# Kernel optimization log

Measured on AMD Instinct MI355X. Metric: run time of the kernel, lower is better.

## Reference

```python
"""One inference step of a hybrid conditioned decoder trunk (DEPTH layers + final RMSNorm), run for a prompt group and a sample group that share every weight.

Layer 2i  : macaron FFN/2 -> [GLA heads || multi-scale pooling groups] (one input proj, one output proj) -> FFN/2
Layer 2i+1: macaron FFN/2 -> [MLA heads || Conformer conv channels]    (one input proj, one output proj) -> FFN/2
Every sub-layer: RMSNorm, adaLN shift/scale from silu(c) @ W + b, gated residual (FFNs additionally weighted 1/2).

Inputs: x_prompt (BATCH,SEQ,D), x_sample (DEC_BATCH,DEC_SEQ,D),
  state_gla (N_EVEN,DEC_BATCH,GLA_HEADS,GLA_DK,GLA_DV), state_pool (N_EVEN,DEC_BATCH,POOL_HIST,POOL_WIDTH),
  cache_ckv (N_ODD,N_POOL,PAGE_SIZE,MLA_KV_RANK), cache_krope (N_ODD,N_POOL,PAGE_SIZE,MLA_ROPE),
  state_conv (N_ODD,DEC_BATCH,CONV_HIST,CONV_CH), page_table (DEC_BATCH,PAST_LEN//PAGE_SIZE) int32,
  c_prompt (BATCH,D), c_sample (DEC_BATCH,D), then weights.
Returns (y_prompt (BATCH,SEQ,D), y_sample (DEC_BATCH,DEC_SEQ,D),
  gla_prompt (N_EVEN,BATCH,4,64,128), gla_sample (N_EVEN,DEC_BATCH,4,64,128),
  pool_prompt (N_EVEN,BATCH,15,512), pool_sample (N_EVEN,DEC_BATCH,15,512),
  ckv_prompt (N_ODD,BATCH,SEQ,256), ckv_sample (N_ODD,DEC_BATCH,DEC_SEQ,256),
  krope_prompt (N_ODD,BATCH,SEQ,32), krope_sample (N_ODD,DEC_BATCH,DEC_SEQ,32),
  conv_prompt (N_ODD,BATCH,30,512), conv_sample (N_ODD,DEC_BATCH,30,512)).
ckv/krope rows are per-token rows in the layout of one slot of the paged pool.
"""
import jax, jax.numpy as jnp
from jax import lax
import numpy as np

D_MODEL = 1024
BATCH = 2
SEQ = 8192
DEPTH = 2
DEC_BATCH = 128
DEC_SEQ = 4
PAST_LEN = 8192
PAGE_SIZE = 128

N_EVEN = (DEPTH + 1) // 2
N_ODD = DEPTH // 2
N_MOD = 9
EPS = 1e-6
NEG = -1e30
GLA_HEADS = 4
GLA_DK = D_MODEL // 16
GLA_DV = D_MODEL // 8
GLA_GATE_RANK = 16
GLA_TAU = 16.0
GLA_CHUNK = 64
POOL_WINDOWS = (2, 4, 8, 16)
POOL_GROUP = D_MODEL // 8
POOL_WIDTH = len(POOL_WINDOWS) * POOL_GROUP
POOL_HIST = max(POOL_WINDOWS) - 1
MLA_HEADS = 8
MLA_Q_RANK = 3 * D_MODEL // 8
MLA_KV_RANK = D_MODEL // 4
MLA_NOPE = D_MODEL // 16
MLA_ROPE = D_MODEL // 32
MLA_V = D_MODEL // 16
MLA_SCALE = (MLA_NOPE + MLA_ROPE) ** -0.5
ROPE_BASE = 10000.0
Q_BLOCK = 128
CONV_WIDTH = 31
CONV_CH = D_MODEL // 2
CONV_HIST = CONV_WIDTH - 1
D_FF = 2816
EV_IN_SIZES = (GLA_HEADS * GLA_DK, GLA_HEADS * GLA_DK, GLA_HEADS * GLA_DV, GLA_HEADS * GLA_DV, GLA_GATE_RANK, POOL_WIDTH)
EV_IN = sum(EV_IN_SIZES)
EV_OUT = GLA_HEADS * GLA_DV + POOL_WIDTH
OD_IN_SIZES = (MLA_Q_RANK, MLA_KV_RANK, MLA_ROPE, 2 * CONV_CH)
OD_IN = sum(OD_IN_SIZES)
OD_OUT = MLA_HEADS * MLA_V + CONV_CH


def split_cols(z, sizes):
    idx = np.cumsum(sizes)[:-1].tolist()
    return jnp.split(z, idx, axis=-1)


def rmsnorm(x, g):
    xf = x.astype(jnp.float32)
    y = xf * lax.rsqrt(jnp.mean(xf * xf, axis=-1, keepdims=True) + EPS)
    return (y * g.astype(jnp.float32)).astype(x.dtype)


def layernorm(x, g, b):
    xf = x.astype(jnp.float32)
    mu = jnp.mean(xf, axis=-1, keepdims=True)
    var = jnp.mean(jnp.square(xf - mu), axis=-1, keepdims=True)
    y = (xf - mu) * lax.rsqrt(var + EPS)
    return (y * g.astype(jnp.float32) + b.astype(jnp.float32)).astype(x.dtype)


def rope(x, pos):
    half = x.shape[-1] // 2
    freqs = ROPE_BASE ** (-jnp.arange(half, dtype=jnp.float32) / half)
    ang = pos.astype(jnp.float32)[:, None] * freqs[None, :]
    shape = (pos.shape[0],) + (1,) * (x.ndim - 3) + (half,)
    cos = jnp.cos(ang).reshape(shape)
    sin = jnp.sin(ang).reshape(shape)
    xf = x.astype(jnp.float32)
    x1, x2 = xf[..., :half], xf[..., half:]
    return jnp.concatenate([x1 * cos - x2 * sin, x2 * cos + x1 * sin], axis=-1).astype(x.dtype)


def modulate(x, g, shift, scale):
    return rmsnorm(x, g) * (1.0 + scale[:, None, :]) + shift[:, None, :]


def swiglu(h, w1, w3, w2):
    return (jax.nn.silu(h @ w1) * (h @ w3)) @ w2


def gla_recurrence(q, k, v, log_a, s0):
    '''Gated linear attention S_t = diag(a_t) S_{t-1} + k_t^T v_t, o_t = q_t S_t, in chunk form (exact per token).
    q, k, log_a: (B,T,H,DK); v: (B,T,H,DV); s0: (B,H,DK,DV).'''
    B, T, H, _ = q.shape
    DV = v.shape[-1]
    C = GLA_CHUNK if T % GLA_CHUNK == 0 else T
    n = T // C

    def chunks(t):
        return t.astype(jnp.float32).reshape(B, n, C, H, t.shape[-1]).transpose(1, 0, 3, 2, 4)

    causal = jnp.tril(jnp.ones((C, C), dtype=bool))

    def step(S, inp):
        qc, kc, vc, ac = inp
        b = jnp.cumsum(ac, axis=2)
        b_last = b[:, :, -1:, :]
        qi = qc * jnp.exp(b)
        ki = kc * jnp.exp(-b)
        att = jnp.where(causal, jnp.einsum('bhtk,bhsk->bhts', qi, ki), 0.0)
        o = jnp.einsum('bhtk,bhkv->bhtv', qi, S) + jnp.einsum('bhts,bhsv->bhtv', att, vc)
        S = jnp.exp(b_last)[:, :, 0, :, None] * S + jnp.einsum('bhsk,bhsv->bhkv', kc * jnp.exp(b_last - b), vc)
        return S, o

    S, o = lax.scan(step, s0.astype(jnp.float32), (chunks(q), chunks(k), chunks(v), chunks(log_a)))
    o = o.transpose(1, 0, 3, 2, 4).reshape(B, T, H, DV)
    return o.astype(v.dtype), S.astype(s0.dtype)


def pool_mix(u, hist, p0, pool_w, pool_scale):
    '''Causal multi-scale pooling: group g takes the trailing mean over POOL_WINDOWS[g] positions (cumsum form), minus the token.
    u: (B,T,POOL_WIDTH); hist: (B,POOL_HIST,POOL_WIDTH) previous rows (zeros before position 0).'''
    B, T, _ = u.shape
    L = POOL_HIST
    full = jnp.concatenate([hist, u], axis=1)
    cs = jnp.cumsum(full.astype(jnp.float32), axis=1)
    cs = jnp.concatenate([jnp.zeros((B, 1, POOL_WIDTH), jnp.float32), cs], axis=1)
    t = jnp.arange(T)
    means = []
    for g, w in enumerate(POOL_WINDOWS):
        sl = slice(g * POOL_GROUP, (g + 1) * POOL_GROUP)
        win = cs[:, L + 1:, sl] - cs[:, L + 1 - w:L + 1 - w + T, sl]
        cnt = jnp.minimum(p0 + t + 1, w).astype(jnp.float32)
        means.append(win / cnt[None, :, None])
    pooled = jnp.concatenate(means, axis=-1).astype(u.dtype) - u
    mixed = jnp.einsum('btgc,gcd->btgd', pooled.reshape(B, T, len(POOL_WINDOWS), POOL_GROUP), pool_w)
    return mixed.reshape(B, T, POOL_WIDTH) * pool_scale, full[:, -L:]


def even_mixer(h, s0, hist, p0, w_in, gate_w2, gate_b, out_norm, pool_w, pool_scale, w_out):
    B, T, _ = h.shape
    q, k, v, r, g_low, u = split_cols(h @ w_in, EV_IN_SIZES)
    log_a = jax.nn.log_sigmoid((g_low @ gate_w2 + gate_b).astype(jnp.float32)) / GLA_TAU
    hd = lambda t, d: t.reshape(B, T, GLA_HEADS, d)
    o, S = gla_recurrence(hd(q, GLA_DK) * (GLA_DK ** -0.5), hd(k, GLA_DK), hd(v, GLA_DV), hd(log_a, GLA_DK), s0)
    o = rmsnorm(o, out_norm.reshape(GLA_HEADS, GLA_DV)).reshape(B, T, GLA_HEADS * GLA_DV) * jax.nn.silu(r)
    pooled, hist_new = pool_mix(u, hist, p0, pool_w, pool_scale)
    y = jnp.concatenate([o, pooled], axis=-1) @ w_out
    return y, S, hist_new


def mla_scores(q_lat, q_rope, ckv, kr):
    s = jnp.einsum('bqhr,bkr->bhqk', q_lat, ckv, preferred_element_type=jnp.float32)
    s = s + jnp.einsum('bqhd,bkd->bhqk', q_rope, kr, preferred_element_type=jnp.float32)
    return s * MLA_SCALE


def mla_prompt(q_lat, q_rope, ckv, kr):
    B, T, H, R = q_lat.shape
    blk = Q_BLOCK if T % Q_BLOCK == 0 else T
    nb = T // blk
    kpos = jnp.arange(T)

    def one(args):
        ql, qr, qpos = args
        s = mla_scores(ql, qr, ckv, kr)
        s = jnp.where(kpos[None, :] <= qpos[:, None], s, NEG)
        p = jax.nn.softmax(s, axis=-1).astype(ckv.dtype)
        return jnp.einsum('bhqk,bkr->bqhr', p, ckv)

    to_blocks = lambda t: t.reshape((B, nb, blk) + t.shape[2:]).swapaxes(0, 1)
    out = lax.map(one, (to_blocks(q_lat), to_blocks(q_rope), kpos.reshape(nb, blk)))
    return out.swapaxes(0, 1).reshape(B, T, H, R)


def mla_sample(q_lat, q_rope, ckv, kr, past_ckv, past_kr):
    T = q_lat.shape[1]
    P = past_ckv.shape[1]
    s_past = mla_scores(q_lat, q_rope, past_ckv, past_kr)
    s_new = mla_scores(q_lat, q_rope, ckv, kr)
    s_new = jnp.where(jnp.tril(jnp.ones((T, T), dtype=bool)), s_new, NEG)
    p = jax.nn.softmax(jnp.concatenate([s_past, s_new], axis=-1), axis=-1).astype(ckv.dtype)
    return (jnp.einsum('bhqk,bkr->bqhr', p[..., :P], past_ckv)
            + jnp.einsum('bhqk,bkr->bqhr', p[..., P:], ckv))


def odd_mixer(h, conv_hist, p0, past, w_in, q_norm, w_uq, kv_norm, w_uk, w_uv,
              conv_w, conv_b, conv_norm_g, conv_norm_b, w_out):
    B, T, _ = h.shape
    cq, ckv_raw, kr_raw, glu = split_cols(h @ w_in, OD_IN_SIZES)
    pos = p0 + jnp.arange(T)
    q = (rmsnorm(cq, q_norm) @ w_uq).reshape(B, T, MLA_HEADS, MLA_NOPE + MLA_ROPE)
    q_nope, q_rope = q[..., :MLA_NOPE], rope(q[..., MLA_NOPE:], pos)
    q_lat = jnp.einsum('bthd,rhd->bthr', q_nope, w_uk)
    ckv = rmsnorm(ckv_raw, kv_norm)
    kr = rope(kr_raw, pos)
    if past is None:
        lat = mla_prompt(q_lat, q_rope, ckv, kr)
    else:
        lat = mla_sample(q_lat, q_rope, ckv, kr, past[0], past[1])
    attn = jnp.einsum('bthr,rhv->bthv', lat, w_uv).reshape(B, T, MLA_HEADS * MLA_V)
    a, gt = jnp.split(glu, 2, axis=-1)
    u = a * jax.nn.sigmoid(gt)
    full = jnp.concatenate([conv_hist, u], axis=1)
    cv = lax.conv_general_dilated(full, conv_w[:, None, :], window_strides=(1,), padding='VALID',
                                  dimension_numbers=('NWC', 'WIO', 'NWC'), feature_group_count=CONV_CH)
    cv = jax.nn.silu(layernorm(cv + conv_b, conv_norm_g, conv_norm_b))
    y = jnp.concatenate([attn, cv], axis=-1) @ w_out
    return y, ckv, kr, full[:, -CONV_HIST:]


def forward(x, c, p0, gla_init, pool_init, conv_init, mla_past, p):
    B = x.shape[0]
    new_gla, new_pool, new_ckv, new_kr, new_conv = [], [], [], [], []
    for layer in range(DEPTH):
        mod = (jax.nn.silu(c) @ p['ada_w'][layer] + p['ada_b'][layer]).reshape(B, N_MOD, D_MODEL)
        h = modulate(x, p['norm_g'][layer, 0], mod[:, 0], mod[:, 1])
        x = x + 0.5 * mod[:, 2][:, None, :] * swiglu(h, p['ffn_w1'][layer, 0], p['ffn_w3'][layer, 0], p['ffn_w2'][layer, 0])
        h = modulate(x, p['norm_g'][layer, 1], mod[:, 3], mod[:, 4])
        i = layer // 2
        if layer % 2 == 0:
            y, S, hist = even_mixer(h, gla_init[i], pool_init[i], p0, p['ev_w_in'][i], p['ev_gate_w2'][i], p['ev_gate_b'][i],
                                    p['ev_out_norm'][i], p['ev_pool_w'][i], p['ev_pool_scale'][i], p['ev_w_out'][i])
            new_gla.append(S)
            new_pool.append(hist)
        else:
            past = None if mla_past is None else mla_past[i]
            y, ckv, kr, chist = odd_mixer(h, conv_init[i], p0, past, p['od_w_in'][i], p['od_q_norm'][i], p['od_w_uq'][i],
                                          p['od_kv_norm'][i], p['od_w_uk'][i], p['od_w_uv'][i], p['od_conv_w'][i],
                                          p['od_conv_b'][i], p['od_conv_norm_g'][i], p['od_conv_norm_b'][i], p['od_w_out'][i])
            new_ckv.append(ckv)
            new_kr.append(kr)
            new_conv.append(chist)
        x = x + mod[:, 5][:, None, :] * y
        h = modulate(x, p['norm_g'][layer, 2], mod[:, 6], mod[:, 7])
        x = x + 0.5 * mod[:, 8][:, None, :] * swiglu(h, p['ffn_w1'][layer, 1], p['ffn_w3'][layer, 1], p['ffn_w2'][layer, 1])
    y = rmsnorm(x, p['final_norm'])
    return (y, jnp.stack(new_gla), jnp.stack(new_pool), jnp.stack(new_ckv), jnp.stack(new_kr), jnp.stack(new_conv))


def setup_inputs(seed: int = 0) -> dict:
    key = jax.random.key(seed)
    ks = iter(jax.random.split(key, 64))
    nrm = lambda shape, s: jax.random.normal(next(ks), shape, jnp.float32) * s
    D = D_MODEL
    n_pages = PAST_LEN // PAGE_SIZE
    n_used = DEC_BATCH * n_pages
    n_pool = (5 * n_used + 3) // 4
    x_prompt = nrm((BATCH, SEQ, D), 1.0)
    x_sample = nrm((DEC_BATCH, DEC_SEQ, D), 1.0)
    state_gla = nrm((N_EVEN, DEC_BATCH, GLA_HEADS, GLA_DK, GLA_DV), 0.5)
    state_pool = nrm((N_EVEN, DEC_BATCH, POOL_HIST, POOL_WIDTH), 1.0)
    cache_ckv = nrm((N_ODD, n_pool, PAGE_SIZE, MLA_KV_RANK), 1.0)
    cache_krope = nrm((N_ODD, n_pool, PAGE_SIZE, MLA_ROPE), 1.0)
    state_conv = nrm((N_ODD, DEC_BATCH, CONV_HIST, CONV_CH), 0.5)
    page_table = jax.random.permutation(next(ks), n_pool)[:n_used].astype(jnp.int32).reshape(DEC_BATCH, n_pages)
    c_prompt = nrm((BATCH, D), 1.0)
    c_sample = nrm((DEC_BATCH, D), 1.0)
    return {
        'x_prompt': x_prompt, 'x_sample': x_sample,
        'state_gla': state_gla, 'state_pool': state_pool,
        'cache_ckv': cache_ckv, 'cache_krope': cache_krope, 'state_conv': state_conv,
        'page_table': page_table, 'c_prompt': c_prompt, 'c_sample': c_sample,
        'ada_w': nrm((DEPTH, D, N_MOD * D), D ** -0.5),
        'ada_b': nrm((DEPTH, N_MOD * D), 0.02),
        'norm_g': 1.0 + nrm((DEPTH, 3, D), 0.02),
        'ffn_w1': nrm((DEPTH, 2, D, D_FF), D ** -0.5),
        'ffn_w3': nrm((DEPTH, 2, D, D_FF), D ** -0.5),
        'ffn_w2': nrm((DEPTH, 2, D_FF, D), D_FF ** -0.5),
        'ev_w_in': nrm((N_EVEN, D, EV_IN), D ** -0.5),
        'ev_gate_w2': nrm((N_EVEN, GLA_GATE_RANK, GLA_HEADS * GLA_DK), GLA_GATE_RANK ** -0.5),
        'ev_gate_b': nrm((N_EVEN, GLA_HEADS * GLA_DK), 0.02),
        'ev_out_norm': 1.0 + nrm((N_EVEN, GLA_HEADS * GLA_DV), 0.02),
        'ev_pool_w': nrm((N_EVEN, len(POOL_WINDOWS), POOL_GROUP, POOL_GROUP), POOL_GROUP ** -0.5),
        'ev_pool_scale': 1.0 + nrm((N_EVEN, POOL_WIDTH), 0.1),
        'ev_w_out': nrm((N_EVEN, EV_OUT, D), EV_OUT ** -0.5),
        'od_w_in': nrm((N_ODD, D, OD_IN), D ** -0.5),
        'od_q_norm': 1.0 + nrm((N_ODD, MLA_Q_RANK), 0.02),
        'od_w_uq': nrm((N_ODD, MLA_Q_RANK, MLA_HEADS * (MLA_NOPE + MLA_ROPE)), MLA_Q_RANK ** -0.5),
        'od_kv_norm': 1.0 + nrm((N_ODD, MLA_KV_RANK), 0.02),
        'od_w_uk': nrm((N_ODD, MLA_KV_RANK, MLA_HEADS, MLA_NOPE), MLA_KV_RANK ** -0.5),
        'od_w_uv': nrm((N_ODD, MLA_KV_RANK, MLA_HEADS, MLA_V), MLA_KV_RANK ** -0.5),
        'od_conv_w': nrm((N_ODD, CONV_WIDTH, CONV_CH), CONV_WIDTH ** -0.5),
        'od_conv_b': nrm((N_ODD, CONV_CH), 0.02),
        'od_conv_norm_g': 1.0 + nrm((N_ODD, CONV_CH), 0.02),
        'od_conv_norm_b': nrm((N_ODD, CONV_CH), 0.02),
        'od_w_out': nrm((N_ODD, OD_OUT, D), OD_OUT ** -0.5),
        'final_norm': 1.0 + nrm((D,), 0.02),
    }


def reference(x_prompt, x_sample, state_gla, state_pool, cache_ckv, cache_krope, state_conv, page_table,
              c_prompt, c_sample, ada_w, ada_b, norm_g, ffn_w1, ffn_w3, ffn_w2,
              ev_w_in, ev_gate_w2, ev_gate_b, ev_out_norm, ev_pool_w, ev_pool_scale, ev_w_out,
              od_w_in, od_q_norm, od_w_uq, od_kv_norm, od_w_uk, od_w_uv, od_conv_w, od_conv_b,
              od_conv_norm_g, od_conv_norm_b, od_w_out, final_norm):
    p = dict(ada_w=ada_w, ada_b=ada_b, norm_g=norm_g, ffn_w1=ffn_w1, ffn_w3=ffn_w3, ffn_w2=ffn_w2,
             ev_w_in=ev_w_in, ev_gate_w2=ev_gate_w2, ev_gate_b=ev_gate_b, ev_out_norm=ev_out_norm,
             ev_pool_w=ev_pool_w, ev_pool_scale=ev_pool_scale, ev_w_out=ev_w_out,
             od_w_in=od_w_in, od_q_norm=od_q_norm, od_w_uq=od_w_uq, od_kv_norm=od_kv_norm,
             od_w_uk=od_w_uk, od_w_uv=od_w_uv, od_conv_w=od_conv_w, od_conv_b=od_conv_b,
             od_conv_norm_g=od_conv_norm_g, od_conv_norm_b=od_conv_norm_b, od_w_out=od_w_out,
             final_norm=final_norm)
    B = x_prompt.shape[0]
    DB = x_sample.shape[0]
    dt = x_prompt.dtype
    gla0 = jnp.zeros((N_EVEN, B, GLA_HEADS, GLA_DK, GLA_DV), state_gla.dtype)
    pool0 = jnp.zeros((N_EVEN, B, POOL_HIST, POOL_WIDTH), dt)
    conv0 = jnp.zeros((N_ODD, B, CONV_HIST, CONV_CH), dt)
    y_prompt, gla_p, pool_p, ckv_p, kr_p, conv_p = forward(x_prompt, c_prompt, 0, gla0, pool0, conv0, None, p)
    past_len = page_table.shape[1] * cache_ckv.shape[2]
    mla_past = [(cache_ckv[i, page_table].reshape(DB, past_len, MLA_KV_RANK),
                 cache_krope[i, page_table].reshape(DB, past_len, MLA_ROPE)) for i in range(N_ODD)]
    y_sample, gla_s, pool_s, ckv_s, kr_s, conv_s = forward(x_sample, c_sample, past_len, state_gla, state_pool,
                                                           state_conv, mla_past, p)
    return (y_prompt, y_sample, gla_p, gla_s, pool_p, pool_s, ckv_p, ckv_s, kr_p, kr_s, conv_p, conv_s)
```

## Files before the change

kernel.hip:

```cpp
#include <hip/hip_runtime.h>
#include <cstdio>
#include <cstdint>
#define GAS __attribute__((address_space(1)))
#define LAS __attribute__((address_space(3)))
constexpr int DM = 1024, MP = 16384, MS = 512, MT = MP + MS, TP = 8192, NBAT = 130, FF = 2816;
constexpr int MODLD = 18432;
constexpr int ZE = 2304, ZO = 1792;
constexpr float QSCALE = 0.10206207261596577f * 1.4426950408889634f;
__device__ __forceinline__ int bidx(int row) { return row < MP ? (row >> 13) : 2 + ((row - MP) >> 2); }
__device__ __forceinline__ int posof(int row) { return row < MP ? (row & (TP - 1)) : TP + ((row - MP) & 3); }
__device__ __forceinline__ float bf2f(unsigned short b) { return __uint_as_float(((unsigned)b) << 16); }
__device__ __forceinline__ unsigned f2bf(float f) { unsigned u = __builtin_bit_cast(unsigned, f); return (u + 0x7fffu + ((u >> 16) & 1u)) >> 16; }
__device__ __forceinline__ unsigned pk2(float lo, float hi) { return f2bf(lo) | (f2bf(hi) << 16); }
__device__ __forceinline__ float sigmoidf_(float x) { return 1.0f / (1.0f + __expf(-x)); }
__device__ __forceinline__ float siluf_(float x) { return x / (1.0f + __expf(-x)); }
namespace pg8 {
#define PG8_LAS __attribute__((address_space(3)))
typedef unsigned short bf16_t;
typedef short bf16x8 __attribute__((ext_vector_type(8)));
typedef float f32x4 __attribute__((ext_vector_type(4)));
typedef unsigned u32x4 __attribute__((ext_vector_type(4)));
constexpr int BM = 256, BK = 64, HALF = 128, HTB = HALF * BK * 2  , STAGE_BYTES = 8 * HTB, NXCD = 8, WGM = 8;

__host__ __device__ __forceinline__ int lds_byte(int r, int c) { const int st = (r >> 4) * 2 + (c >> 5), rr = r & 15, cc = c & 31, ob = rr * 64 + cc * 2; return st * 1024 + (ob ^ (((ob >> 9) & 1) << 5)); }
__host__ __device__ __forceinline__ void stage_rc(int b, int& R, int& C) { const int st = b / 1024, sb = b % 1024, swz = sb ^ (((sb >> 9) & 1) << 5); R = (st >> 1) * 16 + swz / 64; C = (st & 1) * 32 + (swz % 64) / 2; }
__host__ __device__ __forceinline__ int perm32(int rho) { const int n = rho >> 4, i = rho & 15; return 8 * (i >> 2) + 4 * n + (i & 3); }

struct Unit { int pm, pn, koff; };
struct Gemm { const bf16_t* A; const bf16_t* Bt; int M, N, K, lda, ldb; };

struct StaticOrder {
    int nM, nN, nwg, G, c;
    __host__ __device__ void init(int M, int N, int G_, int c_) { nM = M / BM; nN = N / BM; nwg = nM * nN; G = G_; c = c_; }
    __host__ __device__ bool next(int i, Unit& u) const {
        const long L = (long)i * G + c; if (L >= nwg) return false;
        int wgid = (int)L; { const int q = nwg / NXCD, r = nwg % NXCD, xcd = wgid % NXCD, off = wgid / NXCD; wgid = (xcd < r ? xcd * (q + 1) : r * (q + 1) + (xcd - r) * q) + off; }
        const int nig = WGM * nN, gid = wgid / nig, fm = gid * WGM, gsz = (nM - fm) < WGM ? (nM - fm) : WGM;
        u.pm = fm + ((wgid % nig) % gsz); u.pn = (wgid % nig) / gsz; u.koff = 0; return true;
    }
    __device__ __forceinline__ void a_ready(const Unit&) const {}
    __device__ __forceinline__ void done(const Unit&) const {}
};
struct SplitKOrder {
    int pm0, nP, nN, nch, kc, G, c;
    __device__ bool next(int i, Unit& u) const { const int j = i * G + c; if (j >= nP * nN * nch) return false; const int ch = j % nch, t = j / nch; u.pn = t % nN; u.pm = pm0 + t / nN; u.koff = ch * kc; return true; }
    __device__ __forceinline__ void a_ready(const Unit&) const {}
    __device__ __forceinline__ void done(const Unit&) const {}
};

__device__ __forceinline__ unsigned cvt_pk_bf16(float lo, float hi) { unsigned r; asm volatile("v_cvt_pk_bf16_f32 %0, %1, %2" : "=v"(r) : "v"(lo), "v"(hi)); return r; }

struct EpiPlain {
    static constexpr bool PERM = true, AFTER_DRAIN = false;
    bf16_t* O; int ldc;
    __device__ __forceinline__ void operator()(const f32x4 (&acc)[2][2][4][2], const Unit& u, int wr, int wc, int fr, int fq) const {
        const int row0 = u.pm * BM + wr * 64 + fr, col0 = u.pn * BM + wc * 32 + 8 * fq;
#pragma unroll
        for (int ai = 0; ai < 2; ++ai)
#pragma unroll
            for (int m = 0; m < 4; ++m) { bf16_t* rowp = O + (size_t)(row0 + ai * HALF + m * 16) * ldc + col0;
#pragma unroll
                for (int bj = 0; bj < 2; ++bj) { const f32x4 v0 = acc[ai][bj][m][0], v1 = acc[ai][bj][m][1];
                    u32x4 w; w.x = cvt_pk_bf16(v0[0], v0[1]); w.y = cvt_pk_bf16(v0[2], v0[3]); w.z = cvt_pk_bf16(v1[0], v1[1]); w.w = cvt_pk_bf16(v1[2], v1[3]);
                    *(u32x4*)(rowp + bj * HALF) = w; } }
    }
};
struct EpiSwiglu {
    static constexpr bool PERM = true, AFTER_DRAIN = false;
    bf16_t* O; int ldc;
    __device__ __forceinline__ void operator()(const f32x4 (&acc)[2][2][4][2], const Unit& u, int wr, int wc, int fr, int fq) const {
        const int row0 = u.pm * BM + wr * 64 + fr, col0 = u.pn * HALF + wc * 32 + 8 * fq;
#pragma unroll
        for (int ai = 0; ai < 2; ++ai)
#pragma unroll
            for (int m = 0; m < 4; ++m) { bf16_t* rowp = O + (size_t)(row0 + ai * HALF + m * 16) * ldc + col0;
                float o[8];
#pragma unroll
                for (int n = 0; n < 2; ++n)
#pragma unroll
                    for (int e = 0; e < 4; ++e) { const float g = acc[ai][0][m][n][e], uu = acc[ai][1][m][n][e]; o[n * 4 + e] = siluf_(g) * uu; }
                u32x4 w; w.x = cvt_pk_bf16(o[0], o[1]); w.y = cvt_pk_bf16(o[2], o[3]); w.z = cvt_pk_bf16(o[4], o[5]); w.w = cvt_pk_bf16(o[6], o[7]);
                *(u32x4*)rowp = w; }
    }
};
struct EpiRes {
    static constexpr bool PERM = false, AFTER_DRAIN = false;
    const float* bp; const float* bs; float* out; const float* gate; float coef;
    __device__ __forceinline__ void operator()(const f32x4 (&acc)[2][2][4][2], const Unit& u, int wr, int wc, int fr, int fq) const {
#pragma unroll
        for (int ai = 0; ai < 2; ++ai)
#pragma unroll
            for (int m = 0; m < 4; ++m) { const int row = u.pm * BM + ai * HALF + wr * 64 + m * 16 + fr; const int b = bidx(row);
                const float* base = (row < MP ? bp : bs) + (size_t)row * DM; const float* gr = gate + (size_t)b * MODLD; float* orow = out + (size_t)row * DM;
#pragma unroll
                for (int bj = 0; bj < 2; ++bj)
#pragma unroll
                    for (int n = 0; n < 2; ++n) { const int col = u.pn * BM + bj * HALF + wc * 32 + n * 16 + 4 * fq;
                        const f32x4 xin = *(const f32x4*)(base + col), g = *(const f32x4*)(gr + col);
                        *(f32x4*)(orow + col) = xin + (g * coef) * acc[ai][bj][m][n]; } }
    }
};
struct EpiPartial {
    static constexpr bool PERM = false, AFTER_DRAIN = false;
    float* slab;
    __device__ __forceinline__ void operator()(const f32x4 (&acc)[2][2][4][2], const Unit& u, int wr, int wc, int fr, int fq) const {
        float* sb = slab + (size_t)(u.koff >> 8) * (MS * DM);
#pragma unroll
        for (int ai = 0; ai < 2; ++ai)
#pragma unroll
            for (int m = 0; m < 4; ++m) { const int row = u.pm * BM + ai * HALF + wr * 64 + m * 16 + fr - MP; float* orow = sb + (size_t)row * DM;
#pragma unroll
                for (int bj = 0; bj < 2; ++bj)
#pragma unroll
                    for (int n = 0; n < 2; ++n) { const int col = u.pn * BM + bj * HALF + wc * 32 + n * 16 + 4 * fq; *(f32x4*)(orow + col) = acc[ai][bj][m][n]; } }
    }
};
struct EpiMod {
    static constexpr bool PERM = false, AFTER_DRAIN = false;
    float* out; const float* bias;
    __device__ __forceinline__ void operator()(const f32x4 (&acc)[2][2][4][2], const Unit& u, int wr, int wc, int fr, int fq) const {
#pragma unroll
        for (int ai = 0; ai < 2; ++ai)
#pragma unroll
            for (int m = 0; m < 4; ++m) { const int row = u.pm * BM + ai * HALF + wr * 64 + m * 16 + fr; float* orow = out + (size_t)row * MODLD;
#pragma unroll
                for (int bj = 0; bj < 2; ++bj)
#pragma unroll
                    for (int n = 0; n < 2; ++n) { const int col = u.pn * BM + bj * HALF + wc * 32 + n * 16 + 4 * fq;
                        *(f32x4*)(orow + col) = acc[ai][bj][m][n] + *(const f32x4*)(bias + col); } }
    }
};
struct EpiQ {
    static constexpr bool PERM = false, AFTER_DRAIN = false;
    bf16_t* O; const float* rt;
    __device__ __forceinline__ void operator()(const f32x4 (&acc)[2][2][4][2], const Unit& u, int wr, int wc, int fr, int fq) const {
        typedef unsigned u32x2 __attribute__((ext_vector_type(2)));
#pragma unroll
        for (int ai = 0; ai < 2; ++ai)
#pragma unroll
            for (int m = 0; m < 4; ++m) { const int row = u.pm * BM + ai * HALF + wr * 64 + m * 16 + fr; const int pos = posof(row);
                const float* rtp = rt + (size_t)pos * 32 + 8 * fq;
#pragma unroll
                for (int bj = 0; bj < 2; ++bj) { const int gc0 = u.pn * BM + bj * HALF + wc * 32; const bool isrope = (gc0 % 96) == 64;
                    f32x4 v0 = acc[ai][bj][m][0] * QSCALE, v1 = acc[ai][bj][m][1] * QSCALE;
                    if (isrope) { const f32x4 cs0 = *(const f32x4*)(rtp), cs1 = *(const f32x4*)(rtp + 4);
                        const float c[4] = {cs0[0], cs0[2], cs1[0], cs1[2]}, s[4] = {cs0[1], cs0[3], cs1[1], cs1[3]};
                        f32x4 a, b;
#pragma unroll
                        for (int e = 0; e < 4; ++e) { a[e] = v0[e] * c[e] - v1[e] * s[e]; b[e] = v1[e] * c[e] + v0[e] * s[e]; }
                        v0 = a; v1 = b; }
                    bf16_t* p = O + (size_t)row * 768 + gc0 + 4 * fq;
                    u32x2 w0; w0.x = cvt_pk_bf16(v0[0], v0[1]); w0.y = cvt_pk_bf16(v0[2], v0[3]); *(u32x2*)p = w0;
                    u32x2 w1; w1.x = cvt_pk_bf16(v1[0], v1[1]); w1.y = cvt_pk_bf16(v1[2], v1[3]); *(u32x2*)(p + 16) = w1; }
                asm volatile("" ::: "memory"); }
    }
};

template <class Epi, class Sched, bool ALIGN_EPI = false, bool SP2 = false>
__device__ __forceinline__ void gemm_phase(PG8_LAS unsigned char* lds, const Gemm g, const Sched& S, const Epi& E) {
    int tid = threadIdx.x; asm volatile("" : "+v"(tid));
    const int wid = __builtin_amdgcn_readfirstlane(tid >> 6), lane = tid & 63, wr = wid >> 2, wc = wid & 3, fr = lane & 15, fq = lane >> 4;
    const int K = g.K, nt = K / BK;
    unsigned voffA[2], voffB[2];
#pragma unroll
    for (int i = 0; i < 2; ++i) { int R, C; stage_rc(tid * 16 + i * 8192, R, C); const int Rb = Epi::PERM ? ((R & ~31) + perm32(R & 31)) : R;
        voffA[i] = (unsigned)(R * g.lda + C) * 2u; voffB[i] = (unsigned)(Rb * g.ldb + C) * 2u; }
    const size_t kstep = (size_t)(BK * 2);
    const int lda = g.lda, ldb = g.ldb;
    const size_t hstepA = (size_t)HALF * lda * 2, hstepB = (size_t)HALF * ldb * 2;
    const size_t tstepA = 2 * hstepA, tstepB = 2 * hstepB;
    const unsigned ldsw = (unsigned)wid * 1024u;
    const int aoff = lds_byte(wr * 64 + fr, fq * 8), boff = lds_byte(wc * 32 + fr, fq * 8);
#define PG8_SA(b, h) (((b) * 2 + (h)) * HTB)
#define PG8_SB(b, h) ((4 + (b) * 2 + (h)) * HTB)
#define PG8_STAGE(bufoff, gbase, voff) do { _Pragma("unroll") for (int _i = 0; _i < 2; ++_i) \
        __builtin_amdgcn_global_load_lds((const unsigned*)((const char*)(gbase) + (voff)[_i]), (PG8_LAS unsigned*)(lds + (bufoff) + ldsw + _i * 8192), 16, 0, 0); } while (0)
#define PG8_LDA(dst, b, h) do { _Pragma("unroll") for (int m = 0; m < 4; ++m) _Pragma("unroll") for (int k = 0; k < 2; ++k) dst[m][k] = *(const PG8_LAS bf16x8*)(lds + PG8_SA(b, h) + aoff + m * 2048 + k * 1024); } while (0)
#define PG8_LDB(dst, b, h) do { _Pragma("unroll") for (int n = 0; n < 2; ++n) _Pragma("unroll") for (int k = 0; k < 2; ++k) dst[n][k] = *(const PG8_LAS bf16x8*)(lds + PG8_SB(b, h) + boff + n * 2048 + k * 1024); } while (0)
#define PG8_MMA(ai, bj, At, Bt) do { __builtin_amdgcn_s_setprio(1); _Pragma("unroll") for (int m = 0; m < 4; ++m) _Pragma("unroll") for (int n = 0; n < 2; ++n) _Pragma("unroll") for (int k = 0; k < 2; ++k) \
        acc[ai][bj][m][n] = __builtin_amdgcn_mfma_f32_16x16x32_bf16(Bt[n][k], At[m][k], acc[ai][bj][m][n], 0, 0, 0); __builtin_amdgcn_s_setprio(0); } while (0)
#define PG8_WAIT_V(n) asm volatile("s_waitcnt vmcnt(" #n ")" ::: "memory")
#define PG8_WAIT_L(n) asm volatile("s_waitcnt lgkmcnt(" #n ")" ::: "memory")
#define PG8_BAR __builtin_amdgcn_s_barrier()
#define PG8_SCHED __builtin_amdgcn_sched_barrier(0)
    Unit cur, nxt; int ui = 0;
    if (!S.next(0, cur)) return;
    f32x4 acc[2][2][4][2];
#pragma unroll
    for (int a = 0; a < 2; ++a)
#pragma unroll
        for (int b = 0; b < 2; ++b)
#pragma unroll
            for (int m = 0; m < 4; ++m)
#pragma unroll
                for (int n = 0; n < 2; ++n) acc[a][b][m][n] = (f32x4){0.f, 0.f, 0.f, 0.f};
    bf16x8 At[4][2], B0[2][2], B1[2][2];
    const char* cA = (const char*)g.A + (size_t)cur.pm * tstepA + (size_t)cur.koff * 2; const char* cB = (const char*)g.Bt + (size_t)cur.pn * tstepB + (size_t)cur.koff * 2;
    S.a_ready(cur);
    if constexpr (SP2) {
        PG8_STAGE(PG8_SB(0, 0), cB, voffB); PG8_STAGE(PG8_SB(0, 1), cB + hstepB, voffB); PG8_STAGE(PG8_SA(0, 0), cA, voffA); PG8_STAGE(PG8_SA(0, 1), cA + hstepA, voffA);
        if (wr == 1) PG8_BAR;
        PG8_WAIT_V(2); PG8_BAR;
        PG8_STAGE(PG8_SB(1, 0), cB + kstep, voffB); PG8_STAGE(PG8_SA(1, 0), cA + kstep, voffA); PG8_STAGE(PG8_SB(1, 1), cB + hstepB + kstep, voffB);
        PG8_WAIT_V(6); PG8_BAR;
    } else {
        PG8_STAGE(PG8_SB(0, 0), cB, voffB); PG8_STAGE(PG8_SA(0, 0), cA, voffA); PG8_STAGE(PG8_SB(0, 1), cB + hstepB, voffB); PG8_STAGE(PG8_SA(0, 1), cA + hstepA, voffA);
        if (wr == 1) PG8_BAR;
        PG8_WAIT_V(4); PG8_BAR;
        PG8_STAGE(PG8_SB(1, 0), cB + kstep, voffB); PG8_STAGE(PG8_SA(1, 0), cA + kstep, voffA); PG8_STAGE(PG8_SB(1, 1), cB + hstepB + kstep, voffB);
        PG8_WAIT_V(6); PG8_BAR;
    }
    for (;;) {
        const bool has_next = S.next(ui + 1, nxt);
        const char* nA = has_next ? (const char*)g.A + (size_t)nxt.pm * tstepA + (size_t)nxt.koff * 2 : cA; const char* nB = has_next ? (const char*)g.Bt + (size_t)nxt.pn * tstepB + (size_t)nxt.koff * 2 : cB;
        for (int t = 0; t < nt; t += 2) {
            const bool last = (t == nt - 2);
            const char* a1 = cA + (size_t)(t + 1) * kstep;
            const char* a2 = last ? nA : cA + (size_t)(t + 2) * kstep; const char* b2 = last ? nB : cB + (size_t)(t + 2) * kstep;
            const char* a3 = a2 + kstep; const char* b3 = b2 + kstep;
            if (last && has_next) S.a_ready(nxt);
            if constexpr (SP2) {
            PG8_LDB(B0, 0, 0); PG8_LDB(B1, 0, 1); PG8_SCHED; PG8_LDA(At, 0, 0); PG8_STAGE(PG8_SA(1, 1), a1 + hstepA, voffA);
            PG8_WAIT_V(8); PG8_WAIT_L(0); PG8_BAR; PG8_MMA(0, 0, At, B0); PG8_MMA(0, 1, At, B1); PG8_BAR; PG8_SCHED;
            PG8_LDA(At, 0, 1); PG8_STAGE(PG8_SB(0, 0), b2, voffB); PG8_STAGE(PG8_SB(0, 1), b2 + hstepB, voffB); PG8_STAGE(PG8_SA(0, 0), a2, voffA);
            PG8_WAIT_V(8); PG8_WAIT_L(0); PG8_BAR; PG8_MMA(1, 0, At, B0); PG8_MMA(1, 1, At, B1); PG8_BAR; PG8_SCHED;
            PG8_LDB(B0, 1, 0); PG8_LDB(B1, 1, 1); PG8_SCHED; PG8_LDA(At, 1, 0); PG8_STAGE(PG8_SA(0, 1), a2 + hstepA, voffA);
            PG8_WAIT_V(8); PG8_WAIT_L(0); PG8_BAR; PG8_MMA(0, 0, At, B0); PG8_MMA(0, 1, At, B1); PG8_BAR; PG8_SCHED;
            PG8_LDA(At, 1, 1); PG8_STAGE(PG8_SB(1, 0), b3, voffB); PG8_STAGE(PG8_SB(1, 1), b3 + hstepB, voffB); PG8_STAGE(PG8_SA(1, 0), a3, voffA);
            PG8_WAIT_V(8); PG8_WAIT_L(0); PG8_BAR; PG8_MMA(1, 0, At, B0); PG8_MMA(1, 1, At, B1); PG8_BAR; PG8_SCHED;
            } else {
            PG8_LDB(B0, 0, 0); PG8_SCHED; PG8_LDA(At, 0, 0); PG8_STAGE(PG8_SA(1, 1), a1 + hstepA, voffA);
            PG8_WAIT_L(8); PG8_BAR; PG8_WAIT_L(0); PG8_MMA(0, 0, At, B0); PG8_BAR; PG8_SCHED;
            PG8_LDB(B1, 0, 1); PG8_STAGE(PG8_SB(0, 0), b2, voffB);
            PG8_BAR; PG8_WAIT_L(0); PG8_MMA(0, 1, At, B1); PG8_BAR;
            PG8_LDA(At, 0, 1); PG8_STAGE(PG8_SA(0, 0), a2, voffA);
            PG8_BAR; PG8_WAIT_L(0); PG8_MMA(1, 0, At, B0); PG8_BAR; PG8_SCHED;
            PG8_STAGE(PG8_SB(0, 1), b2 + hstepB, voffB);
            PG8_WAIT_V(6); PG8_BAR; PG8_MMA(1, 1, At, B1); PG8_BAR;
            PG8_LDB(B0, 1, 0); PG8_SCHED; PG8_LDA(At, 1, 0); PG8_STAGE(PG8_SA(0, 1), a2 + hstepA, voffA);
            PG8_WAIT_L(8); PG8_BAR; PG8_WAIT_L(0); PG8_MMA(0, 0, At, B0); PG8_BAR; PG8_SCHED;
            PG8_LDB(B1, 1, 1); PG8_STAGE(PG8_SB(1, 0), b3, voffB);
            PG8_BAR; PG8_WAIT_L(0); PG8_MMA(0, 1, At, B1); PG8_BAR;
            PG8_LDA(At, 1, 1); PG8_STAGE(PG8_SA(1, 0), a3, voffA);
            PG8_BAR; PG8_WAIT_L(0); PG8_MMA(1, 0, At, B0); PG8_BAR; PG8_SCHED;
            PG8_STAGE(PG8_SB(1, 1), b3 + hstepB, voffB);
            PG8_WAIT_V(6); PG8_BAR; PG8_MMA(1, 1, At, B1); PG8_BAR;
            }
        }
        if constexpr (ALIGN_EPI) { if (wr == 0) PG8_BAR; }
        if constexpr (!Epi::AFTER_DRAIN) { E(acc, cur, wr, wc, fr, fq); S.done(cur); }
        if (!has_next) break;
#pragma unroll
        for (int a = 0; a < 2; ++a)
#pragma unroll
            for (int b = 0; b < 2; ++b)
#pragma unroll
                for (int m = 0; m < 4; ++m)
#pragma unroll
                    for (int n = 0; n < 2; ++n) acc[a][b][m][n] = (f32x4){0.f, 0.f, 0.f, 0.f};
        cur = nxt; cA = nA; cB = nB; ++ui;
        if constexpr (ALIGN_EPI) { if (wr == 1) PG8_BAR; }
    }
    PG8_WAIT_V(0);
    if constexpr (!ALIGN_EPI) { if (wr == 0) PG8_BAR; }
    PG8_BAR;
    if constexpr (Epi::AFTER_DRAIN) { E.fused(acc, cur, wr, wc, fr, fq, lds, wid, lane); S.done(cur); }
#undef PG8_SA
#undef PG8_SB
#undef PG8_STAGE
#undef PG8_LDA
#undef PG8_LDB
#undef PG8_MMA
#undef PG8_WAIT_V
#undef PG8_WAIT_L
#undef PG8_BAR
#undef PG8_SCHED
}
}
constexpr size_t MiB = 1u << 20;
constexpr size_t WS_CTL = 0, CTL_ZERO_BYTES = 1 * MiB;
constexpr size_t WS_W13T = 2 * MiB, W13T_STRIDE = 11 * MiB;
constexpr size_t WS_W2T = 46 * MiB, W2T_STRIDE = 5767168;
constexpr size_t WS_EVIN = 68 * MiB, WS_EVOUT = 73 * MiB, WS_ODIN = 75 * MiB, WS_ODOUT = 79 * MiB, WS_WUQ = 81 * MiB, WS_WKV = 82 * MiB;
constexpr size_t WS_ADAT = 83 * MiB, WS_SC = 119 * MiB, WS_RT = 120 * MiB, WS_MOD = 122 * MiB;
constexpr size_t WS_X = 140 * MiB, WS_H = 206 * MiB, WS_ACT = 239 * MiB, WS_Z = 330 * MiB, WS_OP = 405 * MiB;
constexpr size_t WS_US = 438 * MiB, WS_DS = 470 * MiB, WS_CQN = 471 * MiB, WS_CKVB = 484 * MiB, WS_KRB = 493 * MiB, WS_Q = 495 * MiB, WS_KV = 520 * MiB;
constexpr size_t WS_PART = 552 * MiB, WS_QD = 586 * MiB, WS_SLAB = 592 * MiB, WS_DUMMY = 616 * MiB, WS_END = 682 * MiB;
constexpr int NSPLIT = 8, PART_F = 32 * 256 + 64;
constexpr size_t O_Y = 0, O_GLAP = 17301504, O_GLAS = O_GLAP + 65536, O_POOLP = O_GLAS + 4194304, O_POOLS = O_POOLP + 15360, O_CKV = O_POOLS + 983040,
                 O_KR = O_CKV + 4325376, O_CONVP = O_KR + 540672, O_CONVS = O_CONVP + 30720, O_END = O_CONVS + 1966080;
constexpr int CW_TMO = 0, CW_CODE = 1, CW_BAR = 4096;
constexpr int RING_BYTES = 131072, LDSCTL_OFF = RING_BYTES, MISC_OFF = LDSCTL_OFF + 320, LDS_BYTES = 147456;
constexpr int NWAVES = 8;

typedef unsigned short bf16;
typedef unsigned v4u __attribute__((ext_vector_type(4)));
typedef unsigned v2u __attribute__((ext_vector_type(2)));
typedef float f32x4 __attribute__((ext_vector_type(4)));
typedef float f32x2 __attribute__((ext_vector_type(2)));
typedef float f32x16 __attribute__((ext_vector_type(16)));
typedef short bf16x8 __attribute__((ext_vector_type(8)));
typedef short s16x4 __attribute__((ext_vector_type(4)));
typedef GAS unsigned gu32;
#define RLX_AGENT __ATOMIC_RELAXED, __HIP_MEMORY_SCOPE_AGENT
#define LDS_WAIT() asm volatile("s_waitcnt lgkmcnt(0)" ::: "memory")
#define VM_WAIT() asm volatile("s_waitcnt vmcnt(0)" ::: "memory")

#define XB_TMO      128
#define XB_XCNT(j)  (256  + 64 * (j))
#define XB_XSUB(j)  (1280 + 64 * (j))
#define XB_XGEN(j)  (2304 + 64 * (j))
#define XB_TOP      3328
#define XB_TOPGEN   3392
#define XCD_BAR_WORDS 3456
#define XB_SPIN_CAP (1u << 18)

__device__ __forceinline__ unsigned xb_ld(unsigned* p)              { return __hip_atomic_load(p, __ATOMIC_RELAXED, __HIP_MEMORY_SCOPE_AGENT); }
__device__ __forceinline__ unsigned xb_add(unsigned* p, unsigned v) { return __hip_atomic_fetch_add(p, v, __ATOMIC_RELAXED, __HIP_MEMORY_SCOPE_AGENT); }
__device__ __forceinline__ unsigned xb_xcc_id() { return (unsigned)__builtin_amdgcn_s_getreg((3 << 11) | 20) & 0xFu; }
#define XB_SPIN(cond, bar) do { unsigned _sp = 0; while (cond) { __builtin_amdgcn_s_sleep(1); \
    if ((++_sp & 255u) == 0u) { if (xb_ld(&(bar)[XB_TMO])) break; if (_sp > XB_SPIN_CAP) { atomicAdd(&(bar)[XB_TMO], 1u); break; } } } } while (0)

struct XcdBarrier {
    unsigned* bar; unsigned x;
    volatile LAS unsigned* st;
};

__device__ __forceinline__ XcdBarrier xcd_barrier_post(unsigned* bar, volatile LAS unsigned* st) {
    XcdBarrier b; b.bar = bar; b.x = xb_xcc_id(); b.st = st;
    if (threadIdx.x == 0) (void)xb_add(&bar[XB_XCNT(b.x)], 1u);
    return b;
}
__device__ __forceinline__ void xcd_barrier_complete(unsigned* bar, unsigned x, unsigned& nloc, unsigned& nx) {
    const unsigned G = gridDim.x * gridDim.y * gridDim.z;
    unsigned sum, cnt, mine, sp = 0u;
    for (;;) {
        sum = 0u; cnt = 0u; mine = 0u;
#pragma unroll
        for (unsigned j = 0; j < 16; ++j) { const unsigned c = xb_ld(&bar[XB_XCNT(j)]); sum += c; cnt += (c > 0u) ? 1u : 0u; mine = (j == x) ? c : mine; }
        if (sum == G) break;
        __builtin_amdgcn_s_sleep(1);
        if ((++sp & 255u) == 0u) { if (xb_ld(&bar[XB_TMO])) break; if (sp > XB_SPIN_CAP) { atomicAdd(&bar[XB_TMO], 1u); break; } }
    }
    nloc = mine > 0u ? mine : 1u; nx = cnt > 0u ? cnt : 1u;
}

__device__ __forceinline__ void xcd_barrier(const XcdBarrier& b) {
    asm volatile("s_waitcnt vmcnt(0)" ::: "memory");
    __syncthreads();
    if (threadIdx.x == 0) {
        unsigned* bar = b.bar;
        __builtin_amdgcn_s_waitcnt(0);
        unsigned nloc = b.st[0], nx = b.st[1];
        if (nloc == 0u) { xcd_barrier_complete(bar, b.x, nloc, nx); b.st[0] = nloc; b.st[1] = nx; }
        const unsigned old = xb_add(&bar[XB_XSUB(b.x)], 1u);
        const unsigned gen = old / nloc;
        if (old + 1u == (gen + 1u) * nloc) {
            __builtin_amdgcn_fence(__ATOMIC_RELEASE, "agent");
            asm volatile("s_waitcnt vmcnt(0)" ::: "memory");
            const unsigned og = xb_add(&bar[XB_TOP], 1u);
            const unsigned tg = og / nx;
            if (og + 1u == (tg + 1u) * nx) xb_add(&bar[XB_TOPGEN], 1u);
            else XB_SPIN(xb_ld(&bar[XB_TOPGEN]) == tg, bar);
            __builtin_amdgcn_fence(__ATOMIC_ACQUIRE, "agent");
            xb_add(&bar[XB_XGEN(b.x)], 1u);
            asm volatile("s_waitcnt vmcnt(0)" ::: "memory");
        } else {
            XB_SPIN(xb_ld(&bar[XB_XGEN(b.x)]) == gen, bar);
            __builtin_amdgcn_fence(__ATOMIC_ACQUIRE, "agent");
            asm volatile("s_waitcnt vmcnt(0)" ::: "memory");
        }
    }
    __syncthreads();
}
struct Args { const void* in[35]; float* out; unsigned char* ws; int ph_lo, ph_hi, use_bar, k_q, k_kv, pad; };
struct Frame {
    LAS unsigned char* lds;
    volatile LAS unsigned* MISC;
    gu32* ctl;
    int tid, lane, wave, G, bx;
    unsigned char* ws; float* out;
};
__device__ __forceinline__ float wave_sum(float v) {
#pragma unroll
    for (int o = 1; o < 64; o <<= 1) v += __shfl_xor(v, o);
    return v;
}
__device__ __forceinline__ float half_sum(float v) {
#pragma unroll
    for (int o = 1; o < 32; o <<= 1) v += __shfl_xor(v, o);
    return v;
}
#define WS_PTR(T, off) ((T*)(F.ws + (off)))

enum { RM_ID = 0, RM_W1 = 1, RM_W3 = 2, RM_EVIN = 3 };
__device__ __forceinline__ int map_row(int mode, int n) {
    if (mode == RM_W1) return 256 * (n >> 7) + (n & 127);
    if (mode == RM_W3) return 256 * (n >> 7) + 128 + (n & 127);
    if (mode == RM_EVIN) return n < 1536 ? n : (n < 1552 ? 2048 + (n - 1536) : 1536 + (n - 1552));
    return n;
}
__device__ __forceinline__ void p0_transpose_item(const float* W, int N, bf16* WT, int ldk, int mode, LAS float* scr, int item, int lane) {
    const int nblk = (N + 31) / 32, kb = item / nblk, nb = item % nblk, k0 = 64 * kb, n0 = 32 * nb;
    const bool okc = (n0 + (lane & 31)) < N;
    float tv[32];
#pragma unroll
    for (int i = 0; i < 32; ++i) { const int kk = 2 * i + (lane >> 5); tv[i] = okc ? __builtin_nontemporal_load(W + (size_t)(k0 + kk) * N + n0 + (lane & 31)) : 0.f; }
#pragma unroll
    for (int i = 0; i < 32; ++i) { const int kk = 2 * i + (lane >> 5); scr[kk * 33 + (lane & 31)] = tv[i]; }
    LDS_WAIT(); asm volatile("" ::: "memory");
    const int c = lane & 7;
#pragma unroll
    for (int j = 0; j < 4; ++j) { const int n = (lane >> 3) + 8 * j; const LAS float* s = scr + (8 * c) * 33 + n;
        v4u o; o.x = pk2(s[0 * 33], s[1 * 33]); o.y = pk2(s[2 * 33], s[3 * 33]); o.z = pk2(s[4 * 33], s[5 * 33]); o.w = pk2(s[6 * 33], s[7 * 33]);
        if (n0 + n < N) *(GAS v4u*)(WT + (size_t)map_row(mode, n0 + n) * ldk + k0 + 8 * c) = o; }
    LDS_WAIT(); asm volatile("" ::: "memory");
}
__device__ __forceinline__ void p0_prologue(Frame& F, const Args& A) {
    LAS float* scr = (LAS float*)(F.lds + F.wave * 16384);
    const int gw = F.bx * NWAVES + F.wave, NGW = F.G * NWAVES;
    const float* ffn_w1 = (const float*)A.in[13]; const float* ffn_w3 = (const float*)A.in[14]; const float* ffn_w2 = (const float*)A.in[15];
    const float* ev_w_in = (const float*)A.in[16]; const float* ev_w_out = (const float*)A.in[22]; const float* od_w_in = (const float*)A.in[23]; const float* od_w_out = (const float*)A.in[33];
    const float* w_uq = (const float*)A.in[25]; const float* w_uk = (const float*)A.in[27]; const float* w_uv = (const float*)A.in[28]; const float* ada_w = (const float*)A.in[10];
    constexpr int I_W1 = 16 * 88, I_W2 = 44 * 32, I_FFN = 2 * I_W1 + I_W2;
    constexpr int I_EVIN = 16 * 65, I_EVOUT = 8 * 32, I_ODIN = 16 * 53, I_ODOUT = 16 * 32, I_UQ = 6 * 24, I_UK = 4 * 16, I_ADA = 16 * 288;
    constexpr int NITEMS = 4 * I_FFN + I_EVIN + I_EVOUT + I_ODIN + I_ODOUT + I_UQ + 2 * I_UK + 2 * I_ADA;
    for (int it = gw; it < NITEMS; it += NGW) {
        int r = it;
        if (r < 4 * I_FFN) { const int i = r / I_FFN; r -= i * I_FFN;
            bf16* w13 = WS_PTR(bf16, WS_W13T + (size_t)i * W13T_STRIDE); bf16* w2 = WS_PTR(bf16, WS_W2T + (size_t)i * W2T_STRIDE);
            if (r < I_W1) { p0_transpose_item(ffn_w1 + (size_t)i * DM * FF, FF, w13, DM, RM_W1, scr, r, F.lane); continue; } r -= I_W1;
            if (r < I_W1) { p0_transpose_item(ffn_w3 + (size_t)i * DM * FF, FF, w13, DM, RM_W3, scr, r, F.lane); continue; } r -= I_W1;
            p0_transpose_item(ffn_w2 + (size_t)i * FF * DM, DM, w2, FF, RM_ID, scr, r, F.lane); continue; }
        r -= 4 * I_FFN;
        if (r < I_EVIN) { p0_transpose_item(ev_w_in, 2064, WS_PTR(bf16, WS_EVIN), DM, RM_EVIN, scr, r, F.lane); continue; } r -= I_EVIN;
        if (r < I_EVOUT) { p0_transpose_item(ev_w_out, DM, WS_PTR(bf16, WS_EVOUT), DM, RM_ID, scr, r, F.lane); continue; } r -= I_EVOUT;
        if (r < I_ODIN) { p0_transpose_item(od_w_in, 1696, WS_PTR(bf16, WS_ODIN), DM, RM_ID, scr, r, F.lane); continue; } r -= I_ODIN;
        if (r < I_ODOUT) { p0_transpose_item(od_w_out, DM, WS_PTR(bf16, WS_ODOUT), DM, RM_ID, scr, r, F.lane); continue; } r -= I_ODOUT;
        if (r < I_UQ) { p0_transpose_item(w_uq, 768, WS_PTR(bf16, WS_WUQ), 384, RM_ID, scr, r, F.lane); continue; } r -= I_UQ;
        if (r < I_UK) { p0_transpose_item(w_uk, 512, WS_PTR(bf16, WS_WKV), 256, RM_ID, scr, r, F.lane); continue; } r -= I_UK;
        if (r < I_UK) { p0_transpose_item(w_uv, 512, WS_PTR(bf16, WS_WKV) + 512 * 256, 256, RM_ID, scr, r, F.lane); continue; } r -= I_UK;
        { const int l = r / I_ADA; r -= l * I_ADA; p0_transpose_item(ada_w + (size_t)l * DM * 9216, 9216, WS_PTR(bf16, WS_ADAT) + (size_t)l * 9216 * DM, DM, RM_ID, scr, r, F.lane); }
    }
    { constexpr int NZ = (240 + 96) * (DM / 8);
      for (int i = F.bx * 512 + F.tid; i < NZ; i += F.G * 512) { const int rr = i / (DM / 8), c8 = i % (DM / 8);
          bf16* dst = rr < 240 ? WS_PTR(bf16, WS_EVIN) + (size_t)(2064 + rr) * DM : WS_PTR(bf16, WS_ODIN) + (size_t)(1696 + rr - 240) * DM;
          *(GAS v4u*)(dst + c8 * 8) = (v4u){0u, 0u, 0u, 0u}; } }
    { const float* pool_w = (const float*)A.in[20]; const float* pool_scale = (const float*)A.in[21]; bf16* evo = WS_PTR(bf16, WS_EVOUT);
      for (int it = gw; it < 512; it += NGW) { const int g = it >> 7, c = it & 127;
          f32x4 acc[4] = {{0.f, 0.f, 0.f, 0.f}, {0.f, 0.f, 0.f, 0.f}, {0.f, 0.f, 0.f, 0.f}, {0.f, 0.f, 0.f, 0.f}};
          for (int d = 0; d < 128; ++d) { const float a = pool_w[(size_t)(g * 128 + c) * 128 + d] * pool_scale[g * 128 + d];
              const float* wr = ev_w_out + (size_t)(512 + g * 128 + d) * DM + 4 * F.lane;
#pragma unroll
              for (int j = 0; j < 4; ++j) acc[j] += a * *(const f32x4*)(wr + 256 * j); }
#pragma unroll
          for (int j = 0; j < 4; ++j)
#pragma unroll
              for (int e = 0; e < 4; ++e) evo[(size_t)(256 * j + 4 * F.lane + e) * DM + 512 + g * 128 + c] = (bf16)f2bf(acc[j][e]); } }
    { const float* cp = (const float*)A.in[8]; const float* cs = (const float*)A.in[9]; bf16* sc = WS_PTR(bf16, WS_SC);
      for (int r = gw; r < 256; r += NGW) { const float* src = r < 2 ? cp + (size_t)r * DM : cs + (size_t)(r - 2) * DM;
#pragma unroll
          for (int j = 0; j < 4; ++j) { f32x4 v = {0.f, 0.f, 0.f, 0.f}; if (r < NBAT) v = *(const f32x4*)(src + 4 * F.lane + 256 * j);
              v2u o; o.x = r < NBAT ? pk2(siluf_(v[0]), siluf_(v[1])) : 0u; o.y = r < NBAT ? pk2(siluf_(v[2]), siluf_(v[3])) : 0u;
              *(GAS v2u*)(sc + (size_t)r * DM + 4 * F.lane + 256 * j) = o; } } }
    { const f32x4* xs = (const f32x4*)A.in[1]; f32x4* xd = (f32x4*)(WS_PTR(float, WS_X) + (size_t)MP * DM);
      for (int i = F.bx * 512 + F.tid; i < MS * DM / 4; i += F.G * 512) xd[i] = xs[i]; }
    { float* rt = WS_PTR(float, WS_RT);
      for (int i = F.bx * 512 + F.tid; i < 8196 * 16; i += F.G * 512) { const int pos = i >> 4, k = i & 15;
          const float freq = exp2f(-(float)k * 0.8304820237218406f);    const float ang = (float)pos * freq; float s, c; sincosf(ang, &s, &c);
          *(f32x2*)(rt + 2 * (size_t)i) = (f32x2){c, s}; } }
}

__device__ __forceinline__ void nm_phase(Frame& F, const float* bp, const float* bs, const float* g, const float* modsh, bf16* H, float* X, const float* slab, int nch, const float* pgate, float pcoef) {
    const int gw = F.bx * NWAVES + F.wave, NGW = F.G * NWAVES;
    f32x4 gv[4];
#pragma unroll
    for (int j = 0; j < 4; ++j) gv[j] = *(const f32x4*)(g + 4 * F.lane + 256 * j);
    for (int row = gw; row < MT; row += NGW) {
        const float* xr = (row < MP ? bp : bs) + (size_t)row * DM + 4 * F.lane;
        f32x4 v[4]; float ss = 0.f;
#pragma unroll
        for (int j = 0; j < 4; ++j) v[j] = *(const f32x4*)(xr + 256 * j);
        if (row >= MP && nch > 0) { f32x4 a[4] = {{0.f, 0.f, 0.f, 0.f}, {0.f, 0.f, 0.f, 0.f}, {0.f, 0.f, 0.f, 0.f}, {0.f, 0.f, 0.f, 0.f}};
            for (int k = 0; k < nch; ++k) { const float* sp = slab + ((size_t)k * MS + (row - MP)) * DM + 4 * F.lane;
#pragma unroll
                for (int j = 0; j < 4; ++j) a[j] += *(const f32x4*)(sp + 256 * j); }
            const float* gp = pgate + (size_t)bidx(row) * MODLD + 4 * F.lane;
#pragma unroll
            for (int j = 0; j < 4; ++j) { v[j] += (*(const f32x4*)(gp + 256 * j) * pcoef) * a[j]; *(f32x4*)(X + (size_t)row * DM + 4 * F.lane + 256 * j) = v[j]; } }
#pragma unroll
        for (int j = 0; j < 4; ++j) ss += (v[j][0] * v[j][0] + v[j][1] * v[j][1]) + (v[j][2] * v[j][2] + v[j][3] * v[j][3]);
        const float rstd = 1.0f / sqrtf(wave_sum(ss) * (1.0f / DM) + 1e-6f);
        const float* mrow = modsh + (size_t)bidx(row) * MODLD + 4 * F.lane;
#pragma unroll
        for (int j = 0; j < 4; ++j) { const f32x4 sh = *(const f32x4*)(mrow + 256 * j), sc = *(const f32x4*)(mrow + DM + 256 * j);
            const f32x4 h = (v[j] * rstd) * gv[j] * (sc + 1.0f) + sh;
            v2u o; o.x = pk2(h[0], h[1]); o.y = pk2(h[2], h[3]);
            *(GAS v2u*)(H + (size_t)row * DM + 4 * F.lane + 256 * j) = o; }
    }
}
__device__ __forceinline__ void final_phase(Frame& F, const float* X, const float* g, float* out, const float* slab, int nch, const float* pgate, float pcoef) {
    const int gw = F.bx * NWAVES + F.wave, NGW = F.G * NWAVES;
    f32x4 gv[4];
#pragma unroll
    for (int j = 0; j < 4; ++j) gv[j] = *(const f32x4*)(g + 4 * F.lane + 256 * j);
    for (int row = gw; row < MT; row += NGW) {
        const float* xr = X + (size_t)row * DM + 4 * F.lane;
        f32x4 v[4]; float ss = 0.f;
#pragma unroll
        for (int j = 0; j < 4; ++j) v[j] = *(const f32x4*)(xr + 256 * j);
        if (row >= MP) { f32x4 a[4] = {{0.f, 0.f, 0.f, 0.f}, {0.f, 0.f, 0.f, 0.f}, {0.f, 0.f, 0.f, 0.f}, {0.f, 0.f, 0.f, 0.f}};
            for (int k = 0; k < nch; ++k) { const float* sp = slab + ((size_t)k * MS + (row - MP)) * DM + 4 * F.lane;
#pragma unroll
                for (int j = 0; j < 4; ++j) a[j] += *(const f32x4*)(sp + 256 * j); }
            const float* gp = pgate + (size_t)bidx(row) * MODLD + 4 * F.lane;
#pragma unroll
            for (int j = 0; j < 4; ++j) v[j] += (*(const f32x4*)(gp + 256 * j) * pcoef) * a[j]; }
#pragma unroll
        for (int j = 0; j < 4; ++j) ss += (v[j][0] * v[j][0] + v[j][1] * v[j][1]) + (v[j][2] * v[j][2] + v[j][3] * v[j][3]);
        const float rstd = 1.0f / sqrtf(wave_sum(ss) * (1.0f / DM) + 1e-6f);
#pragma unroll
        for (int j = 0; j < 4; ++j) *(f32x4*)(out + (size_t)row * DM + 4 * F.lane + 256 * j) = (v[j] * rstd) * gv[j];
    }
}
__device__ __forceinline__ float logsig16(float x) { return (fminf(x, 0.f) - __logf(1.0f + __expf(-fabsf(x)))) * (1.0f / 16.0f); }
__device__ __forceinline__ void gla_cumdecay(Frame& F, const bf16* Z, int row0, int h, const float* gate_w2, const float* gate_b, LAS float* bcs, LAS float* gl, LAS float* seg) {
    const int tid = F.tid;
    { const int t = tid >> 3, j2 = (tid & 7) * 2; const unsigned w = *(const unsigned*)(Z + (size_t)(row0 + t) * ZE + 2048 + j2);
      gl[t * 16 + j2] = bf2f((unsigned short)(w & 0xffffu)); gl[t * 16 + j2 + 1] = bf2f((unsigned short)(w >> 16)); }
    __syncthreads();
    { const int t = tid >> 3, dk8 = (tid & 7) * 8; float x[8];
      { const f32x4 b0 = *(const f32x4*)(gate_b + h * 64 + dk8), b1 = *(const f32x4*)(gate_b + h * 64 + dk8 + 4);
#pragma unroll
        for (int e = 0; e < 4; ++e) { x[e] = b0[e]; x[4 + e] = b1[e]; } }
#pragma unroll
      for (int j = 0; j < 16; ++j) { const float gv = gl[t * 16 + j]; const f32x4 w0 = *(const f32x4*)(gate_w2 + j * 256 + h * 64 + dk8), w1 = *(const f32x4*)(gate_w2 + j * 256 + h * 64 + dk8 + 4);
#pragma unroll
          for (int e = 0; e < 4; ++e) { x[e] += gv * w0[e]; x[4 + e] += gv * w1[e]; } }
#pragma unroll
      for (int e = 0; e < 8; ++e) bcs[t * 64 + dk8 + e] = logsig16(x[e]); }
    __syncthreads();
    { const int dk = tid & 63, sg = tid >> 6; float run = 0.f;
#pragma unroll
      for (int i = 0; i < 8; ++i) { run += bcs[(sg * 8 + i) * 64 + dk]; bcs[(sg * 8 + i) * 64 + dk] = run; }
      seg[sg * 64 + dk] = run; }
    __syncthreads();
    { const int dk = tid & 63, sg = tid >> 6; float pre = 0.f;
      for (int s = 0; s < sg; ++s) pre += seg[s * 64 + dk];
#pragma unroll
      for (int i = 0; i < 8; ++i) bcs[(sg * 8 + i) * 64 + dk] += pre; }
    __syncthreads();
}
__device__ __forceinline__ void gla_g1_unit(Frame& F, const Args& A, int unit) {
    const bf16* Z = WS_PTR(bf16, WS_Z); float* US = WS_PTR(float, WS_US); float* DS = WS_PTR(float, WS_DS);
    int tid = threadIdx.x; asm volatile("" : "+v"(tid)); F.tid = tid; F.lane = tid & 63; F.wave = __builtin_amdgcn_readfirstlane(tid >> 6);
    const int bh = unit >> 7, n = unit & 127, b = bh >> 2, h = bh & 3, row0 = b * TP + n * 64;
    LAS float* bcs = (LAS float*)F.lds; LAS float* kk = bcs + 4096; LAS float* vv = kk + 4096; LAS float* gl = vv + 8192; LAS float* seg = gl + 1024;
    gla_cumdecay(F, Z, row0, h, (const float*)A.in[17], (const float*)A.in[18], bcs, gl, seg);
    { const int s = tid >> 3, dk8 = (tid & 7) * 8; const v4u kw = *(const v4u*)(Z + (size_t)(row0 + s) * ZE + 256 + h * 64 + dk8);
#pragma unroll
      for (int e = 0; e < 4; ++e) { const unsigned w = kw[e]; const int d0 = dk8 + 2 * e;
          kk[s * 64 + d0] = bf2f((unsigned short)(w & 0xffffu)) * __expf(bcs[63 * 64 + d0] - bcs[s * 64 + d0]);
          kk[s * 64 + d0 + 1] = bf2f((unsigned short)(w >> 16)) * __expf(bcs[63 * 64 + d0 + 1] - bcs[s * 64 + d0 + 1]); }
      const int dv16 = (tid & 7) * 16;
#pragma unroll
      for (int q = 0; q < 2; ++q) { const v4u vw = *(const v4u*)(Z + (size_t)(row0 + s) * ZE + 512 + h * 128 + dv16 + 8 * q);
#pragma unroll
          for (int e = 0; e < 4; ++e) { vv[s * 128 + dv16 + 8 * q + 2 * e] = bf2f((unsigned short)(vw[e] & 0xffffu)); vv[s * 128 + dv16 + 8 * q + 2 * e + 1] = bf2f((unsigned short)(vw[e] >> 16)); } }
      if (tid < 64) DS[(size_t)unit * 64 + tid] = __expf(bcs[63 * 64 + tid]); }
    __syncthreads();
    { const int dkq = tid >> 5, dvq = tid & 31; f32x4 acc[4] = {{0.f, 0.f, 0.f, 0.f}, {0.f, 0.f, 0.f, 0.f}, {0.f, 0.f, 0.f, 0.f}, {0.f, 0.f, 0.f, 0.f}};
#pragma unroll 4
      for (int s = 0; s < 64; ++s) { const f32x4 a = *(const LAS f32x4*)(kk + s * 64 + 4 * dkq), bv = *(const LAS f32x4*)(vv + s * 128 + 4 * dvq);
#pragma unroll
          for (int i = 0; i < 4; ++i) acc[i] += a[i] * bv; }
#pragma unroll
      for (int i = 0; i < 4; ++i) *(f32x4*)(US + ((size_t)unit * 64 + 4 * dkq + i) * 128 + 4 * dvq) = acc[i]; }
    __syncthreads();
}
__device__ __forceinline__ void gla_g2_phase(Frame& F) {
    float* US = WS_PTR(float, WS_US); const float* DS = WS_PTR(float, WS_DS); float* outp = F.out + O_GLAP;
    for (int gid = F.bx * 512 + F.tid; gid < 8 * 8192; gid += F.G * 512) {
        const int bh = gid >> 13, e = gid & 8191, dk = e >> 7;
        float* up = US + (size_t)bh * 128 * 8192 + e; const float* dp = DS + (size_t)bh * 128 * 64 + dk; float S = 0.f;
        for (int n0 = 0; n0 < 128; n0 += 8) { float uu[8], dd[8];
#pragma unroll
            for (int i = 0; i < 8; ++i) { uu[i] = up[(size_t)(n0 + i) * 8192]; dd[i] = dp[(n0 + i) * 64]; }
#pragma unroll
            for (int i = 0; i < 8; ++i) { up[(size_t)(n0 + i) * 8192] = S; S = dd[i] * S + uu[i]; } }
        outp[gid] = S;
    }
}
__device__ __forceinline__ void gla_g3_unit(Frame& F, const Args& A, int unit) {
    const bf16* Z = WS_PTR(bf16, WS_Z); const float* US = WS_PTR(float, WS_US); bf16* OP = WS_PTR(bf16, WS_OP);
    int tid = threadIdx.x; asm volatile("" : "+v"(tid)); F.tid = tid; F.lane = tid & 63; F.wave = __builtin_amdgcn_readfirstlane(tid >> 6);
    const int bh = unit >> 7, n = unit & 127, b = bh >> 2, h = bh & 3, row0 = b * TP + n * 64;
    LAS float* bcs = (LAS float*)F.lds; LAS float* attT = bcs;
    LAS float* qiT = bcs + 4096; LAS float* kiT = qiT + 4096; LAS float* vv = kiT + 4096; LAS float* Sst = vv + 8192; LAS float* gl = Sst + 8192; LAS float* seg = gl + 1024;
    gla_cumdecay(F, Z, row0, h, (const float*)A.in[17], (const float*)A.in[18], bcs, gl, seg);
    { const int t = tid >> 3, dk8 = (tid & 7) * 8;
      const v4u qw = *(const v4u*)(Z + (size_t)(row0 + t) * ZE + h * 64 + dk8), kw = *(const v4u*)(Z + (size_t)(row0 + t) * ZE + 256 + h * 64 + dk8);
#pragma unroll
      for (int e = 0; e < 4; ++e) { const int d0 = dk8 + 2 * e; const float b0 = bcs[t * 64 + d0], b1 = bcs[t * 64 + d0 + 1];
          qiT[d0 * 64 + t] = 0.125f * bf2f((unsigned short)(qw[e] & 0xffffu)) * __expf(b0); qiT[(d0 + 1) * 64 + t] = 0.125f * bf2f((unsigned short)(qw[e] >> 16)) * __expf(b1);
          kiT[d0 * 64 + t] = bf2f((unsigned short)(kw[e] & 0xffffu)) * __expf(-b0); kiT[(d0 + 1) * 64 + t] = bf2f((unsigned short)(kw[e] >> 16)) * __expf(-b1); }
      const int dv16 = (tid & 7) * 16;
#pragma unroll
      for (int q = 0; q < 2; ++q) { const v4u vw = *(const v4u*)(Z + (size_t)(row0 + t) * ZE + 512 + h * 128 + dv16 + 8 * q);
#pragma unroll
          for (int e = 0; e < 4; ++e) { vv[t * 128 + dv16 + 8 * q + 2 * e] = bf2f((unsigned short)(vw[e] & 0xffffu)); vv[t * 128 + dv16 + 8 * q + 2 * e + 1] = bf2f((unsigned short)(vw[e] >> 16)); } }
#pragma unroll
      for (int j = 0; j < 4; ++j) *(LAS f32x4*)(Sst + 4 * (tid + 512 * j)) = *(const f32x4*)(US + (size_t)unit * 8192 + 4 * (tid + 512 * j)); }
    __syncthreads();
    { const int t4 = tid >> 5, s2 = tid & 31; f32x4 a0 = {0.f, 0.f, 0.f, 0.f}, a1 = {0.f, 0.f, 0.f, 0.f};
#pragma unroll 4
      for (int dk = 0; dk < 64; ++dk) { const f32x4 qv = *(const LAS f32x4*)(qiT + dk * 64 + 4 * t4); const f32x2 kv = *(const LAS f32x2*)(kiT + dk * 64 + 2 * s2);
          a0 += qv * kv[0]; a1 += qv * kv[1]; }
#pragma unroll
      for (int i = 0; i < 4; ++i) { if (2 * s2 > 4 * t4 + i) a0[i] = 0.f; if (2 * s2 + 1 > 4 * t4 + i) a1[i] = 0.f; }
      *(LAS f32x4*)(attT + (2 * s2) * 64 + 4 * t4) = a0; *(LAS f32x4*)(attT + (2 * s2 + 1) * 64 + 4 * t4) = a1; }
    __syncthreads();
    { const int t4 = tid >> 5, dvq = tid & 31; f32x4 o[4] = {{0.f, 0.f, 0.f, 0.f}, {0.f, 0.f, 0.f, 0.f}, {0.f, 0.f, 0.f, 0.f}, {0.f, 0.f, 0.f, 0.f}};
#pragma unroll 4
      for (int dk = 0; dk < 64; ++dk) { const f32x4 qv = *(const LAS f32x4*)(qiT + dk * 64 + 4 * t4), sv = *(const LAS f32x4*)(Sst + dk * 128 + 4 * dvq);
#pragma unroll
          for (int i = 0; i < 4; ++i) o[i] += qv[i] * sv; }
      const int smax = 4 * t4 + 3;
      for (int s = 0; s <= smax; ++s) { const f32x4 av = *(const LAS f32x4*)(attT + s * 64 + 4 * t4), v4 = *(const LAS f32x4*)(vv + s * 128 + 4 * dvq);
#pragma unroll
          for (int i = 0; i < 4; ++i) o[i] += av[i] * v4; }
      const f32x4 gn = *(const f32x4*)((const float*)A.in[19] + h * 128 + 4 * dvq);
#pragma unroll
      for (int i = 0; i < 4; ++i) { const float ss = half_sum((o[i][0] * o[i][0] + o[i][1] * o[i][1]) + (o[i][2] * o[i][2] + o[i][3] * o[i][3]));
          const float rstd = 1.0f / sqrtf(ss * (1.0f / 128.0f) + 1e-6f); const int row = row0 + 4 * t4 + i;
          const v2u rw = *(const v2u*)(Z + (size_t)row * ZE + 1024 + h * 128 + 4 * dvq);
          const float r0 = bf2f((unsigned short)(rw.x & 0xffffu)), r1 = bf2f((unsigned short)(rw.x >> 16)), r2 = bf2f((unsigned short)(rw.y & 0xffffu)), r3 = bf2f((unsigned short)(rw.y >> 16));
          v2u ow; ow.x = pk2(o[i][0] * rstd * gn[0] * siluf_(r0), o[i][1] * rstd * gn[1] * siluf_(r1)); ow.y = pk2(o[i][2] * rstd * gn[2] * siluf_(r2), o[i][3] * rstd * gn[3] * siluf_(r3));
          *(GAS v2u*)(OP + (size_t)row * DM + h * 128 + 4 * dvq) = ow; } }
    __syncthreads();
}
__device__ __forceinline__ void gla_sample_unit(Frame& F, const Args& A, int unit) {
    const bf16* Z = WS_PTR(bf16, WS_Z); bf16* OP = WS_PTR(bf16, WS_OP);
    const float* gate_w2 = (const float*)A.in[17]; const float* gate_b = (const float*)A.in[18]; const float* S0g = (const float*)A.in[2] + (size_t)unit * 8192; float* Sout = F.out + O_GLAS + (size_t)unit * 8192;
    int tid = threadIdx.x; asm volatile("" : "+v"(tid)); F.tid = tid; F.lane = tid & 63; F.wave = __builtin_amdgcn_readfirstlane(tid >> 6);
    const int b = unit >> 2, h = unit & 3, row0 = MP + 4 * b;
    LAS float* S0 = (LAS float*)F.lds; LAS float* bc = S0 + 8192; LAS float* qi = bc + 256; LAS float* ki = qi + 256; LAS float* kk = ki + 256; LAS float* vv = kk + 256; LAS float* att = vv + 512; LAS float* gl = att + 16; LAS float* red = gl + 64;
#pragma unroll
    for (int j = 0; j < 4; ++j) *(LAS f32x4*)(S0 + 4 * (tid + 512 * j)) = *(const f32x4*)(S0g + 4 * (tid + 512 * j));
    if (tid < 64) gl[tid] = bf2f(Z[(size_t)(row0 + (tid >> 4)) * ZE + 2048 + (tid & 15)]);
    vv[tid] = bf2f(Z[(size_t)(row0 + (tid >> 7)) * ZE + 512 + h * 128 + (tid & 127)]);
    __syncthreads();
    if (tid < 256) { const int t = tid >> 6, dk = tid & 63; float x = gate_b[h * 64 + dk];
#pragma unroll
        for (int j = 0; j < 16; ++j) x += gl[t * 16 + j] * gate_w2[j * 256 + h * 64 + dk];
        bc[t * 64 + dk] = logsig16(x); }
    __syncthreads();
    if (tid < 64) { float run = 0.f;
#pragma unroll
        for (int t = 0; t < 4; ++t) { run += bc[t * 64 + tid]; bc[t * 64 + tid] = run; } }
    __syncthreads();
    if (tid < 256) { const int t = tid >> 6, dk = tid & 63; const float bb = bc[t * 64 + dk], bl = bc[3 * 64 + dk];
        const float qv = bf2f(Z[(size_t)(row0 + t) * ZE + h * 64 + dk]), kv = bf2f(Z[(size_t)(row0 + t) * ZE + 256 + h * 64 + dk]);
        qi[t * 64 + dk] = 0.125f * qv * __expf(bb); ki[t * 64 + dk] = kv * __expf(-bb); kk[t * 64 + dk] = kv * __expf(bl - bb); }
    __syncthreads();
    if (tid < 16) { const int t = tid >> 2, s = tid & 3; float a = 0.f;
        for (int dk = 0; dk < 64; ++dk) a += qi[t * 64 + dk] * ki[s * 64 + dk];
        att[tid] = (s <= t) ? a : 0.f; }
    __syncthreads();
    { const int t = tid >> 7, dv = tid & 127; float o = 0.f;
#pragma unroll 8
      for (int dk = 0; dk < 64; ++dk) o += qi[t * 64 + dk] * S0[dk * 128 + dv];
#pragma unroll
      for (int s = 0; s < 4; ++s) o += att[t * 4 + s] * vv[s * 128 + dv];
      const float ss = wave_sum(o * o); if (F.lane == 0) red[F.wave] = ss;
      __syncthreads();
      const float tot = red[2 * t] + red[2 * t + 1]; const float rstd = 1.0f / sqrtf(tot * (1.0f / 128.0f) + 1e-6f);
      const float gn = ((const float*)A.in[19])[h * 128 + dv]; const float rr = bf2f(Z[(size_t)(row0 + t) * ZE + 1024 + h * 128 + dv]);
      OP[(size_t)(row0 + t) * DM + h * 128 + dv] = (bf16)f2bf(o * rstd * gn * siluf_(rr)); }
#pragma unroll
    for (int j = 0; j < 4; ++j) { const int e = 4 * (tid + 512 * j), dk = e >> 7, dv = e & 127; const float dec = __expf(bc[3 * 64 + dk]);
        f32x4 sn = *(const LAS f32x4*)(S0 + e) * dec;
#pragma unroll
        for (int s = 0; s < 4; ++s) sn += kk[s * 64 + dk] * *(const LAS f32x4*)(vv + s * 128 + dv);
        *(f32x4*)(Sout + e) = sn; }
    __syncthreads();
}
__device__ __forceinline__ void pool_prompt_unit(Frame& F, int unit) {
    const bf16* Z = WS_PTR(bf16, WS_Z); bf16* OP = WS_PTR(bf16, WS_OP); float* hp = F.out + O_POOLP;
    int c = threadIdx.x; asm volatile("" : "+v"(c));
    const int b = unit >> 7, t0 = (unit & 127) * 64, w = 2 << (c >> 7); const size_t rb = (size_t)b * TP;
    float s = 0.f;
    { float pv[16];
#pragma unroll
      for (int j = 0; j < 16; ++j) { const int t = t0 - 1 - j; pv[j] = (j < w && t >= 0) ? bf2f(Z[(rb + t) * ZE + 1536 + c]) : 0.f; }
#pragma unroll
      for (int j = 0; j < 16; ++j) s += pv[j]; }
#pragma unroll 1
    for (int tb = t0; tb < t0 + 64; tb += 16) { float uv[16], ov[16];
#pragma unroll
        for (int j = 0; j < 16; ++j) { const int t = tb + j; uv[j] = bf2f(Z[(rb + t) * ZE + 1536 + c]); ov[j] = (t - w >= 0) ? bf2f(Z[(rb + t - w) * ZE + 1536 + c]) : 0.f; }
#pragma unroll
        for (int j = 0; j < 16; ++j) { const int t = tb + j; s += uv[j]; s -= ov[j];
            const float cnt = (float)((t + 1 < w) ? t + 1 : w);
            OP[(rb + t) * DM + 512 + c] = (bf16)f2bf(s / cnt - uv[j]);
            if (t >= TP - 15) hp[((size_t)b * 15 + (t - (TP - 15))) * 512 + c] = uv[j]; } }
}
__device__ __forceinline__ void pool_sample_unit(Frame& F, const Args& A, int b) {
    const bf16* Z = WS_PTR(bf16, WS_Z); bf16* OP = WS_PTR(bf16, WS_OP); float* hs = F.out + O_POOLS + (size_t)b * 15 * 512; const float* hin = (const float*)A.in[3] + (size_t)b * 15 * 512;
    int c = threadIdx.x; asm volatile("" : "+v"(c));
    const int w = 2 << (c >> 7); float full[19];
#pragma unroll
    for (int i = 0; i < 15; ++i) full[i] = hin[i * 512 + c];
#pragma unroll
    for (int t = 0; t < 4; ++t) full[15 + t] = bf2f(Z[(size_t)(MP + 4 * b + t) * ZE + 1536 + c]);
#pragma unroll
    for (int t = 0; t < 4; ++t) { float s = 0.f;
#pragma unroll
        for (int j = 0; j < 16; ++j) if (j < w) s += full[15 + t - j];
        OP[(size_t)(MP + 4 * b + t) * DM + 512 + c] = (bf16)f2bf(s / (float)w - full[15 + t]); }
#pragma unroll
    for (int i = 0; i < 15; ++i) hs[i * 512 + c] = full[4 + i];
}
__device__ __forceinline__ void even_mid_phase(Frame& F, const Args& A) {
    constexpr int N1 = 1024, N2 = 512, N3 = 256, N4 = 128;
    for (int u = F.bx; u < N1 + N2 + N3 + N4; u += F.G) {
        if (u < N1) gla_g1_unit(F, A, u);
        else if (u < N1 + N2) gla_sample_unit(F, A, u - N1);
        else if (u < N1 + N2 + N3) pool_prompt_unit(F, u - N1 - N2);
        else pool_sample_unit(F, A, u - N1 - N2 - N3);
    }
}
__device__ __forceinline__ void odd_rows(Frame& F, const Args& A) {
    const bf16* Z = WS_PTR(bf16, WS_Z); bf16* CQN = WS_PTR(bf16, WS_CQN); bf16* CKVB = WS_PTR(bf16, WS_CKVB); bf16* KRB = WS_PTR(bf16, WS_KRB); const float* rt = WS_PTR(float, WS_RT);
    const float* q_norm = (const float*)A.in[24]; const float* kv_norm = (const float*)A.in[26];
    const int gw = F.bx * NWAVES + F.wave, NGW = F.G * NWAVES, lane = F.lane;
    for (int row = gw; row < MT; row += NGW) {
        const bf16* zr = Z + (size_t)row * ZO;
        { float v[6]; float ss = 0.f;
#pragma unroll
          for (int j = 0; j < 3; ++j) { const unsigned w = *(const unsigned*)(zr + 2 * lane + 128 * j); v[2 * j] = bf2f((unsigned short)(w & 0xffffu)); v[2 * j + 1] = bf2f((unsigned short)(w >> 16)); ss += v[2 * j] * v[2 * j] + v[2 * j + 1] * v[2 * j + 1]; }
          const float rstd = 1.0f / sqrtf(wave_sum(ss) * (1.0f / 384.0f) + 1e-6f);
#pragma unroll
          for (int j = 0; j < 3; ++j) { const int c = 2 * lane + 128 * j; *(GAS unsigned*)(CQN + (size_t)row * 384 + c) = pk2(v[2 * j] * rstd * q_norm[c], v[2 * j + 1] * rstd * q_norm[c + 1]); } }
        { const v2u w = *(const v2u*)(zr + 384 + 4 * lane); f32x4 v = {bf2f((unsigned short)(w.x & 0xffffu)), bf2f((unsigned short)(w.x >> 16)), bf2f((unsigned short)(w.y & 0xffffu)), bf2f((unsigned short)(w.y >> 16))};
          const float ss = wave_sum((v[0] * v[0] + v[1] * v[1]) + (v[2] * v[2] + v[3] * v[3])); const float rstd = 1.0f / sqrtf(ss * (1.0f / 256.0f) + 1e-6f);
          const f32x4 o = (v * rstd) * *(const f32x4*)(kv_norm + 4 * lane);
          *(f32x4*)(F.out + O_CKV + (size_t)row * 256 + 4 * lane) = o;
          v2u ob; ob.x = pk2(o[0], o[1]); ob.y = pk2(o[2], o[3]); *(GAS v2u*)(CKVB + (size_t)row * 256 + 4 * lane) = ob; }
        if (lane < 16) { const float x1 = bf2f(zr[640 + lane]), x2 = bf2f(zr[640 + 16 + lane]); const f32x2 cs = *(const f32x2*)(rt + (size_t)posof(row) * 32 + 2 * lane);
          const float o1 = x1 * cs[0] - x2 * cs[1], o2 = x2 * cs[0] + x1 * cs[1];
          F.out[O_KR + (size_t)row * 32 + lane] = o1; F.out[O_KR + (size_t)row * 32 + 16 + lane] = o2;
          KRB[(size_t)row * 32 + lane] = (bf16)f2bf(o1); KRB[(size_t)row * 32 + 16 + lane] = (bf16)f2bf(o2); }
    }
}
template <bool SAMPLE> __device__ __forceinline__ void conv_unit(Frame& F, const Args& A, int unit) {
    constexpr int NTOK = SAMPLE ? 4 : 32, NR = NTOK + 30;
    const bf16* Z = WS_PTR(bf16, WS_Z); bf16* OP = WS_PTR(bf16, WS_OP);
    const float* conv_w = (const float*)A.in[29]; const float* conv_b = (const float*)A.in[30]; const float* ng = (const float*)A.in[31]; const float* nb = (const float*)A.in[32];
    const int c = F.tid; LAS float* ut = (LAS float*)F.lds;
    LAS float* stat = ut + 62 * 512;
    const int b = SAMPLE ? unit : (unit >> 8), t0 = SAMPLE ? 0 : (unit & 255) * 32; const size_t rb = SAMPLE ? (size_t)(MP + 4 * b) : (size_t)b * TP;
    constexpr int FB = SAMPLE ? 17 : 16;
#pragma unroll 1
    for (int r0 = 0; r0 < NR; r0 += FB) { bf16 av[FB], gv[FB]; float hv[FB];
#pragma unroll
        for (int q = 0; q < FB; ++q) { const int rr = r0 + q, t = t0 - 30 + rr; av[q] = 0; gv[q] = 0; hv[q] = 0.f;
            if (rr < NR) { if (t >= 0) { const bf16* zr = Z + (rb + t) * ZO; av[q] = zr[672 + c]; gv[q] = zr[1184 + c]; }
                           else if (SAMPLE) hv[q] = ((const float*)A.in[6])[((size_t)b * 30 + rr) * 512 + c]; } }
#pragma unroll
        for (int q = 0; q < FB; ++q) { const int rr = r0 + q, t = t0 - 30 + rr;
            if (rr < NR) ut[rr * 512 + c] = (t >= 0) ? bf2f(av[q]) * sigmoidf_(bf2f(gv[q])) : hv[q]; } }
    float w[31];
#pragma unroll
    for (int j = 0; j < 31; ++j) w[j] = conv_w[j * 512 + c];
    const float bias = conv_b[c];
    if (SAMPLE) { float* cs = F.out + O_CONVS + (size_t)b * 30 * 512;
        for (int i = 0; i < 30; ++i) cs[i * 512 + c] = ut[(4 + i) * 512 + c]; }
    else if (t0 == TP - 32) { float* cp = F.out + O_CONVP + (size_t)b * 30 * 512;
        for (int i = 0; i < 30; ++i) cp[i * 512 + c] = ut[(32 + i) * 512 + c]; }
#pragma unroll 4
    for (int tt = 0; tt < NTOK; ++tt) { float a = bias;
#pragma unroll
        for (int j = 0; j < 31; ++j) a += w[j] * ut[(tt + j) * 512 + c];
        ut[tt * 512 + c] = a; }
    __syncthreads();
    for (int tt = F.wave; tt < NTOK; tt += NWAVES) { float s1 = 0.f, s2 = 0.f;
#pragma unroll
        for (int j = 0; j < 8; ++j) { const float x = ut[tt * 512 + F.lane + 64 * j]; s1 += x; s2 += x * x; }
        s1 = wave_sum(s1); s2 = wave_sum(s2); const float mean = s1 * (1.0f / 512.0f); const float var = fmaxf(s2 * (1.0f / 512.0f) - mean * mean, 0.f);
        if (F.lane == 0) { stat[2 * tt] = mean; stat[2 * tt + 1] = 1.0f / sqrtf(var + 1e-6f); } }
    __syncthreads();
    const float gg = ng[c], bb = nb[c];
#pragma unroll 4
    for (int tt = 0; tt < NTOK; ++tt) { const float y = (ut[tt * 512 + c] - stat[2 * tt]) * stat[2 * tt + 1] * gg + bb;
        OP[(rb + t0 + tt) * DM + 512 + c] = (bf16)f2bf(siluf_(y)); }
    __syncthreads();
}
__device__ __forceinline__ void odd_thin_phase(Frame& F, const Args& A) {
    odd_rows(F, A);
    for (int u = F.bx; u < 512 + 128; u += F.G) { if (u < 512) conv_unit<false>(F, A, u); else conv_unit<true>(F, A, u - 512); }
}
typedef short v4i16_t __attribute__((ext_vector_type(4)));
__device__ __forceinline__ s16x4 vtr(const LAS unsigned char* p) { return __builtin_bit_cast(s16x4, __builtin_amdgcn_ds_read_tr16_b64_v4i16((LAS v4i16_t*)p)); }
__device__ __forceinline__ int crow(int r, int hi) { return (r & 3) + 8 * (r >> 2) + 4 * hi; }
__device__ __forceinline__ bf16x8 pack8(const f32x16& p, int s8) {
    v4u w; w.x = pg8::cvt_pk_bf16(p[s8 + 0], p[s8 + 1]); w.y = pg8::cvt_pk_bf16(p[s8 + 2], p[s8 + 3]); w.z = pg8::cvt_pk_bf16(p[s8 + 4], p[s8 + 5]); w.w = pg8::cvt_pk_bf16(p[s8 + 6], p[s8 + 7]);
    return __builtin_bit_cast(bf16x8, w);
}
constexpr int PA_KROW = 208, PA_VROW = 144, PA_VOFF = 64 * PA_KROW, PA_BUF = PA_VOFF + 64 * PA_VROW;
__device__ __forceinline__ void pattn_unit(Frame& F, int b, int h, int qb) {
    const bf16* Q = WS_PTR(bf16, WS_Q); const bf16* KV = WS_PTR(bf16, WS_KV); const bf16* KRB = WS_PTR(bf16, WS_KRB); bf16* OP = WS_PTR(bf16, WS_OP);
    int tid = threadIdx.x; asm volatile("" : "+v"(tid));
    const int lane = tid & 63, wid = __builtin_amdgcn_readfirstlane(tid >> 6), r32 = lane & 31, hi = lane >> 5;
    const size_t rb = (size_t)b * TP; const int q0w = 256 * qb + 32 * wid, NT = 4 * (qb + 1);
    LAS unsigned char* L = F.lds;
    const int skey = tid >> 3, sc = tid & 7, rkey = tid >> 2, rc = tid & 3;
    const bf16* gk = KV + (rb + skey) * 1024 + h * 64 + 8 * sc; const bf16* gv = gk + 512; const bf16* gr = KRB + (rb + rkey) * 32 + 8 * rc;
    const int lk = skey * PA_KROW + (sc << 4), lv = PA_VOFF + skey * PA_VROW + (sc << 4), lr = rkey * PA_KROW + ((8 + rc) << 4);
    v4u sk, sv, sr = {0u, 0u, 0u, 0u};
#define PA_LOAD(kt) do { sk = *(const v4u*)(gk + (size_t)(kt) * 64 * 1024); sv = *(const v4u*)(gv + (size_t)(kt) * 64 * 1024); if (tid < 256) sr = *(const v4u*)(gr + (size_t)(kt) * 64 * 32); } while (0)
#define PA_STORE(bufo) do { *(LAS v4u*)(L + (bufo) + lk) = sk; *(LAS v4u*)(L + (bufo) + lv) = sv; if (tid < 256) *(LAS v4u*)(L + (bufo) + lr) = sr; } while (0)
    PA_LOAD(0);
    bf16x8 qf[6];
    { const bf16* qp = Q + (rb + q0w + r32) * 768 + h * 96 + 8 * hi;
#pragma unroll
      for (int kk = 0; kk < 6; ++kk) qf[kk] = *(const bf16x8*)(qp + 16 * kk); }
    f32x16 o0 = {}, o1 = {}; float mrun = -1e30f, lrun = 0.f;
    PA_STORE(0);
    __syncthreads();
    const int aoffk = r32 * PA_KROW + (hi << 4);
    const int g = lane >> 4, i16 = lane & 15, hg = g >> 1;
    const int voff = PA_VOFF + (4 * hg + (i16 >> 2)) * PA_VROW + ((16 * (g & 1) + 4 * (i16 & 3)) << 1);
    for (int kt = 0; kt < NT; ++kt) {
        const int bufo = (kt & 1) * PA_BUF;
        if (kt + 1 < NT) PA_LOAD(kt + 1);
        if (64 * kt <= q0w + 31) {
            f32x16 p0 = {}, p1 = {};
#pragma unroll
            for (int kk = 0; kk < 6; ++kk) {
                const bf16x8 a0 = *(const LAS bf16x8*)(L + bufo + aoffk + 32 * kk), a1 = *(const LAS bf16x8*)(L + bufo + aoffk + 32 * PA_KROW + 32 * kk);
                p0 = __builtin_amdgcn_mfma_f32_32x32x16_bf16(a0, qf[kk], p0, 0, 0, 0); p1 = __builtin_amdgcn_mfma_f32_32x32x16_bf16(a1, qf[kk], p1, 0, 0, 0); }
            if (64 * kt + 63 > q0w) { const int qq = q0w + r32;
#pragma unroll
                for (int r = 0; r < 16; ++r) { const int key = 64 * kt + crow(r, hi); if (key > qq) p0[r] = -INFINITY; if (key + 32 > qq) p1[r] = -INFINITY; } }
            float mt = fmaxf(p0[0], p1[0]);
#pragma unroll
            for (int r = 1; r < 16; ++r) mt = fmaxf(mt, fmaxf(p0[r], p1[r]));
            mt = fmaxf(mt, __shfl_xor(mt, 32));
            const float mnew = fmaxf(mrun, mt), alpha = __builtin_amdgcn_exp2f(mrun - mnew); mrun = mnew;
            float rs = 0.f;
#pragma unroll
            for (int r = 0; r < 16; ++r) { p0[r] = __builtin_amdgcn_exp2f(p0[r] - mnew); p1[r] = __builtin_amdgcn_exp2f(p1[r] - mnew); rs += p0[r] + p1[r]; }
            rs += __shfl_xor(rs, 32); lrun = lrun * alpha + rs;
#pragma unroll
            for (int r = 0; r < 16; ++r) { o0[r] *= alpha; o1[r] *= alpha; }
#pragma unroll
            for (int hf = 0; hf < 2; ++hf)
#pragma unroll
                for (int s = 0; s < 2; ++s) { const bf16x8 pb = pack8(hf ? p1 : p0, 8 * s);
#pragma unroll
                    for (int dt = 0; dt < 2; ++dt) { const int a0 = bufo + voff + (32 * hf + 16 * s) * PA_VROW + 64 * dt, a1 = a0 + 8 * PA_VROW;
                        const s16x4 lo = vtr(L + a0), hh = vtr(L + a1);
                        const bf16x8 va = {lo[0], lo[1], lo[2], lo[3], hh[0], hh[1], hh[2], hh[3]};
                        if (dt == 0) o0 = __builtin_amdgcn_mfma_f32_32x32x16_bf16(va, pb, o0, 0, 0, 0); else o1 = __builtin_amdgcn_mfma_f32_32x32x16_bf16(va, pb, o1, 0, 0, 0); } }
        }
        if (kt + 1 < NT) PA_STORE(((kt + 1) & 1) * PA_BUF);
        __syncthreads();
    }
#undef PA_LOAD
#undef PA_STORE
    const float rl = 1.0f / lrun;
    bf16* op = OP + (rb + q0w + r32) * DM + h * 64;
#pragma unroll
    for (int dt = 0; dt < 2; ++dt)
#pragma unroll
        for (int rq = 0; rq < 4; ++rq) { const f32x16& o = dt ? o1 : o0; v2u w; w.x = pk2(o[4 * rq] * rl, o[4 * rq + 1] * rl); w.y = pk2(o[4 * rq + 2] * rl, o[4 * rq + 3] * rl);
            *(GAS v2u*)(op + 32 * dt + 8 * rq + 4 * hi) = w; }
}

constexpr int DT_ROW = 592, DT_TILE = 64 * DT_ROW, DT_QOFF = 2 * DT_TILE, DT_QN = DT_QOFF + 32 * DT_ROW, DT_ML = 133120;
__device__ __forceinline__ void dattn_unit(Frame& F, const Args& A, int unit) {
    const bf16* Q = WS_PTR(bf16, WS_Q); float* PART = WS_PTR(float, WS_PART) + (size_t)unit * PART_F; float* QD = WS_PTR(float, WS_QD);
    const float* cckv = (const float*)A.in[4]; const float* ckr = (const float*)A.in[5]; const int* ptab = (const int*)A.in[7]; const float* w_uk = (const float*)A.in[27];
    int tid = threadIdx.x; asm volatile("" : "+v"(tid));
    const int lane = tid & 63, wid = __builtin_amdgcn_readfirstlane(tid >> 6), r32 = lane & 31, hi = lane >> 5, b = unit >> 3, sp = unit & 7;
    LAS unsigned char* L = F.lds; LAS float* qn = (LAS float*)(L + DT_QN); LAS float* ml = (LAS float*)(L + DT_ML);
    f32x4 st0[9], st1[9];
    const int wofs = (tid >> 6) * DT_ROW + (tid & 63) * 8, wofr = (tid >> 3) * DT_ROW + 512 + (tid & 7) * 8;
#define DT_LOAD(tl, st) do { const int pid = ptab[b * 64 + sp * 8 + ((tl) >> 1)]; const f32x4* pc = (const f32x4*)(cckv + ((size_t)pid * 128 + ((tl) & 1) * 64) * 256); const f32x4* pr = (const f32x4*)(ckr + ((size_t)pid * 128 + ((tl) & 1) * 64) * 32); \
        _Pragma("unroll") for (int i = 0; i < 8; ++i) st[i] = __builtin_nontemporal_load(pc + tid + 512 * i); \
        st[8] = __builtin_nontemporal_load(pr + tid); } while (0)
#define DT_STORE(bufo, st) do { _Pragma("unroll") for (int i = 0; i < 8; ++i) { v2u w_; w_.x = pg8::cvt_pk_bf16(st[i][0], st[i][1]); w_.y = pg8::cvt_pk_bf16(st[i][2], st[i][3]); *(LAS v2u*)(L + (bufo) + wofs + i * 8 * DT_ROW) = w_; } \
        { v2u w_; w_.x = pg8::cvt_pk_bf16(st[8][0], st[8][1]); w_.y = pg8::cvt_pk_bf16(st[8][2], st[8][3]); *(LAS v2u*)(L + (bufo) + wofr) = w_; } } while (0)
    DT_LOAD(0, st0); DT_LOAD(1, st1);
    { const int t = tid >> 7, c6 = (tid & 127) * 6;
      const bf16* qp = Q + (size_t)(MP + 4 * b + t) * 768 + c6;
#pragma unroll
      for (int e = 0; e < 6; ++e) { const int c = c6 + e, hh = c / 96, d = c % 96; const bf16 v = qp[e];
          if (d < 64) qn[(t * 8 + hh) * 64 + d] = bf2f(v);
          else { const int q = t * 8 + hh, col = 256 + (d - 64); *(LAS bf16*)(L + DT_QOFF + q * DT_ROW + col * 2) = v;
                 if (sp == 0) QD[((size_t)b * 32 + q) * 288 + col] = bf2f(v); } } }
    __syncthreads();
    { const int hh = tid >> 6, rr = tid & 63;
#pragma unroll 1
      for (int j = 0; j < 4; ++j) { const int r = rr + 64 * j; const f32x4* wp = (const f32x4*)(w_uk + ((size_t)r * 8 + hh) * 64); float a0 = 0.f, a1 = 0.f, a2 = 0.f, a3 = 0.f;
#pragma unroll 4
          for (int d4 = 0; d4 < 16; ++d4) { const f32x4 w = wp[d4];
              const f32x4 x0 = *(const LAS f32x4*)(qn + (0 * 8 + hh) * 64 + 4 * d4), x1 = *(const LAS f32x4*)(qn + (1 * 8 + hh) * 64 + 4 * d4), x2 = *(const LAS f32x4*)(qn + (2 * 8 + hh) * 64 + 4 * d4), x3 = *(const LAS f32x4*)(qn + (3 * 8 + hh) * 64 + 4 * d4);
              a0 += (w[0] * x0[0] + w[1] * x0[1]) + (w[2] * x0[2] + w[3] * x0[3]); a1 += (w[0] * x1[0] + w[1] * x1[1]) + (w[2] * x1[2] + w[3] * x1[3]);
              a2 += (w[0] * x2[0] + w[1] * x2[1]) + (w[2] * x2[2] + w[3] * x2[3]); a3 += (w[0] * x3[0] + w[1] * x3[1]) + (w[2] * x3[2] + w[3] * x3[3]); }
          const float av[4] = {a0, a1, a2, a3};
#pragma unroll
          for (int t = 0; t < 4; ++t) { const int q = t * 8 + hh; *(LAS bf16*)(L + DT_QOFF + q * DT_ROW + r * 2) = (bf16)f2bf(av[t]);
              if (sp == 0) QD[((size_t)b * 32 + q) * 288 + r] = av[t]; } } }
    DT_STORE(0, st0);
    __syncthreads();
    DT_LOAD(2, st0);
    const int kh = wid & 1, dq = wid >> 1, g = lane >> 4, i16 = lane & 15, hg = g >> 1;
    f32x16 o0 = {}, o1 = {}; float mrun = -1e30f, lrun = 0.f;
    const int arow = (32 * kh + r32) * DT_ROW + (hi << 4), qrow = DT_QOFF + r32 * DT_ROW + (hi << 4);
    const int voff = (32 * kh + 4 * hg + (i16 >> 2)) * DT_ROW + ((64 * dq + 16 * (g & 1) + 4 * (i16 & 3)) << 1);
#define DT_ITER(tl, bufo, bufn, stn) do { \
        f32x16 p = {}; \
_Pragma("unroll 6") \
        for (int kk = 0; kk < 18; ++kk) { const bf16x8 a = *(const LAS bf16x8*)(L + bufo + arow + 32 * kk), qv = *(const LAS bf16x8*)(L + qrow + 32 * kk); \
            p = __builtin_amdgcn_mfma_f32_32x32x16_bf16(a, qv, p, 0, 0, 0); } \
        float mt = p[0]; \
_Pragma("unroll") \
        for (int r = 1; r < 16; ++r) mt = fmaxf(mt, p[r]); \
        mt = fmaxf(mt, __shfl_xor(mt, 32)); \
        const float mnew = fmaxf(mrun, mt), alpha = __builtin_amdgcn_exp2f(mrun - mnew); mrun = mnew; \
        float rs = 0.f; \
_Pragma("unroll") \
        for (int r = 0; r < 16; ++r) { p[r] = __builtin_amdgcn_exp2f(p[r] - mnew); rs += p[r]; } \
        rs += __shfl_xor(rs, 32); lrun = lrun * alpha + rs; \
_Pragma("unroll") \
        for (int r = 0; r < 16; ++r) { o0[r] *= alpha; o1[r] *= alpha; } \
_Pragma("unroll") \
        for (int s = 0; s < 2; ++s) { const bf16x8 pb = pack8(p, 8 * s); \
_Pragma("unroll") \
            for (int dt = 0; dt < 2; ++dt) { const int a0 = bufo + voff + 16 * s * DT_ROW + 64 * dt, a1 = a0 + 8 * DT_ROW; \
                const s16x4 lo = vtr(L + a0), hh = vtr(L + a1); \
                const bf16x8 va = {lo[0], lo[1], lo[2], lo[3], hh[0], hh[1], hh[2], hh[3]}; \
                if (dt == 0) o0 = __builtin_amdgcn_mfma_f32_32x32x16_bf16(va, pb, o0, 0, 0, 0); else o1 = __builtin_amdgcn_mfma_f32_32x32x16_bf16(va, pb, o1, 0, 0, 0); } } \
        if ((tl) + 1 < 16) DT_STORE(bufn, stn); \
        __syncthreads(); \
        if ((tl) + 3 < 16) DT_LOAD((tl) + 3, stn); } while (0)
    for (int tl = 0; tl < 16; tl += 2) { DT_ITER(tl, 0, DT_TILE, st1); DT_ITER(tl + 1, DT_TILE, 0, st0); }
#undef DT_ITER
#undef DT_LOAD
#undef DT_STORE
    { LAS float* ow = (LAS float*)L + (size_t)wid * 2048;
#pragma unroll
      for (int dt = 0; dt < 2; ++dt)
#pragma unroll
          for (int r = 0; r < 16; ++r) ow[(32 * dt + crow(r, hi)) * 32 + r32] = dt ? o1[r] : o0[r];
      if (hi == 0) { ml[wid * 64 + r32] = mrun; ml[wid * 64 + 32 + r32] = lrun; } }
    __syncthreads();
    { const int q = tid & 31, dvg = tid >> 5, dqq = dvg >> 2;
      const float m0 = ml[(2 * dqq) * 64 + q], m1 = ml[(2 * dqq + 1) * 64 + q], ms = fmaxf(m0, m1);
      const float w0 = __builtin_amdgcn_exp2f(m0 - ms), w1 = __builtin_amdgcn_exp2f(m1 - ms);
      const float ls = w0 * ml[(2 * dqq) * 64 + 32 + q] + w1 * ml[(2 * dqq + 1) * 64 + 32 + q];
#pragma unroll
      for (int j = 0; j < 16; ++j) { const int dv = dvg * 16 + j, dvl = dv & 63;
          PART[dv * 32 + q] = w0 * ((LAS float*)L)[(size_t)(2 * dqq) * 2048 + dvl * 32 + q] + w1 * ((LAS float*)L)[(size_t)(2 * dqq + 1) * 2048 + dvl * 32 + q]; }
      if (dvg == 0) { PART[8192 + q] = ms; PART[8192 + 32 + q] = ls; } }
    __syncthreads();
}
__device__ __forceinline__ void dcombine_unit(Frame& F, const Args& A, int b) {
    const float* PART = WS_PTR(float, WS_PART) + (size_t)b * NSPLIT * PART_F; const float* QD = WS_PTR(float, WS_QD) + (size_t)b * 32 * 288; bf16* OP = WS_PTR(bf16, WS_OP);
    const float* ckv = F.out + O_CKV + (size_t)(MP + 4 * b) * 256; const float* kr = F.out + O_KR + (size_t)(MP + 4 * b) * 32; const float* w_uv = (const float*)A.in[28];
    const int tid = F.tid; LAS float* lat = (LAS float*)F.lds; LAS float* sn = lat + 8192; LAS float* ck = sn + 128;
    for (int i = tid; i < 1024; i += 512) ck[i] = ckv[i];
    if (tid < 128) { const int q = tid >> 2, s = tid & 3; const float* qd = QD + q * 288; const float* cr = ckv + s * 256; const float* krr = kr + s * 32; float a = 0.f;
        for (int r = 0; r < 256; ++r) a += qd[r] * cr[r];
        for (int i = 0; i < 32; ++i) a += qd[256 + i] * krr[i];
        sn[tid] = (s <= (q >> 3)) ? a : -INFINITY; }
    __syncthreads();
    { const int q = tid & 31, dvg = tid >> 5; float mk[NSPLIT], ms = -1e30f;
#pragma unroll
      for (int s = 0; s < NSPLIT; ++s) { mk[s] = PART[(size_t)s * PART_F + 8192 + q]; ms = fmaxf(ms, mk[s]); }
      float pn[4];
#pragma unroll
      for (int s = 0; s < 4; ++s) { pn[s] = sn[q * 4 + s]; ms = fmaxf(ms, pn[s]); }
      float wg[NSPLIT], ls = 0.f;
#pragma unroll
      for (int s = 0; s < NSPLIT; ++s) { wg[s] = __builtin_amdgcn_exp2f(mk[s] - ms); ls += wg[s] * PART[(size_t)s * PART_F + 8192 + 32 + q]; }
#pragma unroll
      for (int s = 0; s < 4; ++s) { pn[s] = __builtin_amdgcn_exp2f(pn[s] - ms); ls += pn[s]; }
      const float rl = 1.0f / ls;
#pragma unroll 4
      for (int j = 0; j < 16; ++j) { const int dv = dvg * 16 + j; float acc = 0.f;
#pragma unroll
          for (int s = 0; s < NSPLIT; ++s) acc += wg[s] * PART[(size_t)s * PART_F + dv * 32 + q];
#pragma unroll
          for (int s = 0; s < 4; ++s) acc += pn[s] * ck[s * 256 + dv];
          lat[q * 256 + dv] = acc * rl; } }
    __syncthreads();
    { const int hh = tid >> 6, v = tid & 63; float a[4] = {0.f, 0.f, 0.f, 0.f};
#pragma unroll 4
      for (int r = 0; r < 256; ++r) { const float w = w_uv[((size_t)r * 8 + hh) * 64 + v];
#pragma unroll
          for (int t = 0; t < 4; ++t) a[t] += w * lat[(t * 8 + hh) * 256 + r]; }
#pragma unroll
      for (int t = 0; t < 4; ++t) OP[(size_t)(MP + 4 * b + t) * DM + hh * 64 + v] = (bf16)f2bf(a[t]); }
    __syncthreads();
}
__device__ __forceinline__ void attn_phase(Frame& F, const Args& A) {
    const bool dfirst = ((F.bx >> 3) & 1) != 0;
#pragma unroll 1
    for (int part = 0; part < 2; ++part) {
#ifndef ATT_NO_D
        if ((part == 0) == dfirst) { for (int du = F.bx; du < 128 * NSPLIT; du += F.G) dattn_unit(F, A, du); }
        else
#endif
#ifndef ATT_NO_P
        { for (int pr2 = 2 * F.bx; pr2 < 512; pr2 += 2 * F.G) {
#pragma unroll 1
                   for (int e = 0; e < 2; ++e) { const int pr = pr2 >> 1, bh = pr >> 4, s = pr & 15; pattn_unit(F, bh >> 3, bh & 7, e ? s : 31 - s); } } }
#else
        {}
#endif
    }
}
constexpr int N_PHASE_IDS = 43;
#ifndef PHMASK
#define PHMASK 0xFFFFFFFFu
#endif
#define EN(n) (((PHMASK) >> (n)) & 1u)
#ifndef PROBE_DUP
#define PROBE_DUP 0u
#endif
__device__ __forceinline__ int opaque_int(int v) { asm volatile("" : "+s"(v)); return v; }
#define NREP(n) ((((PROBE_DUP) >> (n)) & 1u) ? opaque_int(2) : 1)
#define REPSEAM(n) do { if (rep_ + 1 < NREP(n) && args.use_bar) xcd_barrier(bar); } while (0)
#ifndef MK_ONE_LAUNCH
#define MK_ONE_LAUNCH 1
#endif
__global__ void __launch_bounds__(NWAVES * 64, 2) mk_fwd(Args args) {
    extern __shared__ __attribute__((aligned(16))) unsigned char lds[];
    Frame F;
    F.lds = (LAS unsigned char*)lds; F.MISC = (volatile LAS unsigned*)(F.lds + MISC_OFF);
    F.tid = threadIdx.x; F.lane = F.tid & 63; F.wave = __builtin_amdgcn_readfirstlane(F.tid >> 6); F.G = gridDim.x; F.bx = blockIdx.x;
    F.ws = args.ws; F.out = args.out; F.ctl = (gu32*)(args.ws + WS_CTL);
    for (int u = F.tid; u < (LDS_BYTES - LDSCTL_OFF) / 4; u += NWAVES * 64) ((LAS unsigned*)(F.lds + LDSCTL_OFF))[u] = 0u;
    __syncthreads();
    XcdBarrier bar; bar.bar = (unsigned*)(F.ctl + CW_BAR); bar.x = 0; bar.st = nullptr;
    if (args.use_bar) bar = xcd_barrier_post((unsigned*)(F.ctl + CW_BAR), F.MISC + 8);
    const int lo = args.ph_lo, hi = args.ph_hi;
#define RUN(k) (lo <= (k) && (k) < hi)
#define FRESH() do { int t_ = threadIdx.x; asm volatile("" : "+v"(t_)); F.tid = t_; F.lane = t_ & 63; F.wave = __builtin_amdgcn_readfirstlane(t_ >> 6); } while (0)
#define SEAM(k) do { if (args.use_bar && (k) + 1 < hi) xcd_barrier(bar); } while (0)
    LAS unsigned char* ring = F.lds;
    const float* xin_p = (const float*)args.in[0]; const float* xin_s = (const float*)args.in[1] - (size_t)MP * DM;
    float* X = WS_PTR(float, WS_X); bf16* H = WS_PTR(bf16, WS_H); bf16* ACT = WS_PTR(bf16, WS_ACT); bf16* Z = WS_PTR(bf16, WS_Z); bf16* OP = WS_PTR(bf16, WS_OP); float* MOD = WS_PTR(float, WS_MOD);
    const float* norm_g = (const float*)args.in[12];

    if (EN(0) && RUN(0)) { for (int rep_ = 0; rep_ < NREP(0); ++rep_) { FRESH(); p0_prologue(F, args); REPSEAM(0); } SEAM(0); }
    if (EN(1) && RUN(1)) { pg8::Gemm g{WS_PTR(bf16, WS_SC), WS_PTR(bf16, WS_ADAT), 256, MODLD, DM, DM, DM}; pg8::StaticOrder S; S.init(256, MODLD, F.G, F.bx);
        pg8::EpiMod E{MOD, (const float*)args.in[11]};
        pg8::gemm_phase<pg8::EpiMod, pg8::StaticOrder, true, true>(ring, g, S, E); SEAM(1); }
    for (int i = 0; i < 4; ++i) {
        const int pb = 2 + 10 * i, l = i >> 1, f = i & 1;
        const float* src_p = (i == 0) ? xin_p : X; const float* src_s = (i == 0) ? xin_s : X;
        const float* modl = MOD + l * 9216;
        if (EN(2) && RUN(pb + 0)) { for (int rep_ = 0; rep_ < NREP(2); ++rep_) { FRESH(); nm_phase(F, src_p, src_s, norm_g + (l * 3 + (f ? 2 : 0)) * DM, modl + (f ? 6 : 0) * DM, H, X, WS_PTR(float, WS_SLAB), (i == 0 || rep_ > 0) ? 0 : (f ? 4 : 11), (f ? MOD + (l) * 9216 + 5 * DM : MOD + (l - 1) * 9216 + 8 * DM), f ? 1.0f : 0.5f); REPSEAM(2); } SEAM(pb + 0); }
        if (EN(3) && RUN(pb + 1)) { for (int rep_ = 0; rep_ < NREP(3); ++rep_) { pg8::Gemm g{H, WS_PTR(bf16, WS_W13T + (size_t)i * W13T_STRIDE), MT, 2 * FF, DM, DM, DM}; pg8::StaticOrder S; S.init(MT, 2 * FF, F.G, F.bx);
            pg8::EpiSwiglu E{ACT, FF};
            pg8::gemm_phase<pg8::EpiSwiglu, pg8::StaticOrder, true, true>(ring, g, S, E); REPSEAM(3); } SEAM(pb + 1); }
        if (EN(4) && RUN(pb + 2)) { for (int rep_ = 0; rep_ < NREP(4); ++rep_) {
            { pg8::Gemm g{ACT, WS_PTR(bf16, WS_W2T + (size_t)i * W2T_STRIDE), MP, DM, FF, FF, FF}; pg8::StaticOrder S; S.init(MP, DM, F.G, F.bx);
              pg8::EpiRes E{src_p, src_s, rep_ ? WS_PTR(float, WS_DUMMY) : X, modl + (f ? 8 : 2) * DM, 0.5f};
              pg8::gemm_phase<pg8::EpiRes, pg8::StaticOrder, true, true>(ring, g, S, E); }
            __syncthreads();
            { pg8::Gemm g{ACT, WS_PTR(bf16, WS_W2T + (size_t)i * W2T_STRIDE), MT, DM, args.k_kv, FF, FF}; pg8::SplitKOrder S{MP / 256, 2, 4, 11, 256, F.G, F.bx};
              pg8::EpiPartial E{WS_PTR(float, WS_SLAB)};
              pg8::gemm_phase<pg8::EpiPartial, pg8::SplitKOrder, true, true>(ring, g, S, E); }
            REPSEAM(4); } SEAM(pb + 2); }
        if (f == 0) {
            if (EN(5) && RUN(pb + 3)) { for (int rep_ = 0; rep_ < NREP(2); ++rep_) { FRESH(); nm_phase(F, X, X, norm_g + (l * 3 + 1) * DM, modl + 3 * DM, H, X, WS_PTR(float, WS_SLAB), rep_ ? 0 : 11, modl + 2 * DM, 0.5f); REPSEAM(2); } SEAM(pb + 3); }
            if (EN(6) && RUN(pb + 4)) { for (int rep_ = 0; rep_ < NREP(6); ++rep_) { const int NZ = l ? ZO : ZE; pg8::Gemm g{H, WS_PTR(bf16, l ? WS_ODIN : WS_EVIN), MT, NZ, DM, DM, DM}; pg8::StaticOrder S; S.init(MT, NZ, F.G, F.bx);
                pg8::EpiPlain E{Z, NZ};
                pg8::gemm_phase<pg8::EpiPlain, pg8::StaticOrder, true, true>(ring, g, S, E); REPSEAM(6); } SEAM(pb + 4); }
            if (RUN(pb + 5)) { if (l == 0) { if (EN(7)) for (int rep_ = 0; rep_ < NREP(7); ++rep_) { FRESH(); even_mid_phase(F, args); REPSEAM(7); } } else { if (EN(8)) for (int rep_ = 0; rep_ < NREP(8); ++rep_) { FRESH(); odd_thin_phase(F, args); REPSEAM(8); } } SEAM(pb + 5); }
            if (RUN(pb + 6)) { FRESH();
                if (l == 0) { if (EN(9)) gla_g2_phase(F); }
                else { if (EN(10)) { pg8::Gemm g{WS_PTR(bf16, WS_CQN), WS_PTR(bf16, WS_WUQ), MT, 768, args.k_q, args.k_q, args.k_q}; pg8::StaticOrder S; S.init(MT, 768, F.G, F.bx);
                         pg8::EpiQ E{WS_PTR(bf16, WS_Q), WS_PTR(float, WS_RT)};
                         pg8::gemm_phase<pg8::EpiQ, pg8::StaticOrder, true, true>(ring, g, S, E); }
                       __syncthreads();
                       if (EN(16)) { const int nkv = opaque_int(1024), mkv = opaque_int(MP); pg8::Gemm g{WS_PTR(bf16, WS_CKVB), WS_PTR(bf16, WS_WKV), mkv, nkv, args.k_kv, args.k_kv, args.k_kv}; pg8::StaticOrder S; S.init(mkv, nkv, F.G, F.bx);
                         pg8::EpiPlain E{WS_PTR(bf16, WS_KV), nkv};
                         pg8::gemm_phase<pg8::EpiPlain, pg8::StaticOrder, true, true>(ring, g, S, E); } }
                SEAM(pb + 6); }
            if (RUN(pb + 7)) { if (l == 0) { if (EN(11)) for (int rep_ = 0; rep_ < NREP(11); ++rep_) { FRESH(); for (int u = F.bx; u < 1024; u += F.G) gla_g3_unit(F, args, u); REPSEAM(11); } } else { if (EN(12)) for (int rep_ = 0; rep_ < NREP(12); ++rep_) { FRESH(); attn_phase(F, args); REPSEAM(12); } } SEAM(pb + 7); }
            if (RUN(pb + 8)) { FRESH(); if (l == 1) { if (EN(13)) for (int b = F.bx; b < 128; b += F.G) dcombine_unit(F, args, b); SEAM(pb + 8); } }
            if (EN(14) && RUN(pb + 9)) { for (int rep_ = 0; rep_ < NREP(14); ++rep_) {
                { pg8::Gemm g{OP, WS_PTR(bf16, l ? WS_ODOUT : WS_EVOUT), MP, DM, DM, DM, DM}; pg8::StaticOrder S; S.init(MP, DM, F.G, F.bx);
                  pg8::EpiRes E{X, X, rep_ ? WS_PTR(float, WS_DUMMY) : X, modl + 5 * DM, 1.0f};
                  pg8::gemm_phase<pg8::EpiRes, pg8::StaticOrder, true, true>(ring, g, S, E); }
                __syncthreads();
                { pg8::Gemm g{OP, WS_PTR(bf16, l ? WS_ODOUT : WS_EVOUT), MT, DM, args.k_kv, DM, DM}; pg8::SplitKOrder S{MP / 256, 2, 4, 4, 256, F.G, F.bx};
                  pg8::EpiPartial E{WS_PTR(float, WS_SLAB)};
                  pg8::gemm_phase<pg8::EpiPartial, pg8::SplitKOrder, true, true>(ring, g, S, E); }
                REPSEAM(14); } SEAM(pb + 9); }
        }
    }
    if (EN(15) && RUN(42)) { FRESH(); final_phase(F, X, (const float*)args.in[34], F.out + O_Y, WS_PTR(float, WS_SLAB), 11, MOD + 9216 + 8 * DM, 0.5f); }
#undef RUN
#undef SEAM
}

extern "C" void kernel_launch(void* const* d_in, const int* in_sizes, int n_in, void* d_out, int out_size, void* d_ws, size_t ws_size, hipStream_t stream) {
    static int grid = 0;
    if (grid == 0) {
        if (n_in != 35 || (size_t)out_size != O_END || ws_size < WS_END) { fprintf(stderr, "kernel_launch: unexpected shapes: n_in %d out %d ws %zu\n", n_in, out_size, ws_size); grid = -1; return; }
        int dev = 0, cus = 0, per_cu = 0;
        if (hipGetDevice(&dev) != hipSuccess || hipDeviceGetAttribute(&cus, hipDeviceAttributeMultiprocessorCount, dev) != hipSuccess) { grid = -1; return; }
        if (hipFuncSetAttribute((const void*)mk_fwd, hipFuncAttributeMaxDynamicSharedMemorySize, LDS_BYTES) != hipSuccess) { fprintf(stderr, "kernel_launch: hipFuncSetAttribute failed\n"); grid = -1; return; }
        if (hipOccupancyMaxActiveBlocksPerMultiprocessor(&per_cu, (const void*)mk_fwd, NWAVES * 64, LDS_BYTES) != hipSuccess || per_cu < 1) fprintf(stderr, "kernel_launch: occupancy query says %d\n", per_cu);
        (void)hipGetLastError();
        grid = cus;
    }
    if (grid < 0) return;
    if (hipMemsetAsync((char*)d_ws + WS_CTL, 0, CTL_ZERO_BYTES, stream) != hipSuccess) return;
    Args a{};
    for (int i = 0; i < 35; ++i) a.in[i] = d_in[i];
    a.out = (float*)d_out; a.ws = (unsigned char*)d_ws; a.k_q = 384; a.k_kv = 256; a.pad = 0;
#if MK_ONE_LAUNCH
    a.ph_lo = 0; a.ph_hi = N_PHASE_IDS; a.use_bar = 1;
    hipLaunchKernelGGL(mk_fwd, dim3(grid), dim3(NWAVES * 64), LDS_BYTES, stream, a);
#else
    for (int id = 0; id < N_PHASE_IDS; ++id) {
        if (id >= 2 && id < 42) { const int i = (id - 2) / 10, k = (id - 2) % 10; if (k >= 3 && (i & 1)) continue; if (k == 8 && i == 0) continue; }
        a.ph_lo = id; a.ph_hi = id + 1; a.use_bar = 0;
        hipLaunchKernelGGL(mk_fwd, dim3(grid), dim3(NWAVES * 64), LDS_BYTES, stream, a);
    }
#endif
}
```

Baseline: 2.955 ms.

## Prefetch attention K/V LDS fragments into registers and restructure decode combine

In prompt and decode attention, K and transposed-V fragments are read from LDS into registers before the MFMA and softmax work, and decode Q fragments are held in registers instead of being re-read each tile. __syncthreads is replaced by an explicit lgkmcnt wait plus s_barrier, and cross-half reductions use permlane32_swap instead of shuffles. dcombine now stages QD and the cache rows in padded LDS, splits the score dot products across 16 lanes, and batches PART and w_uv loads. More probe NREP hooks are added, all inactive by default. The register-heavy prefetch raises VGPR pressure, which could hurt occupancy or cause spills.

```diff
diff --git a/kernel.hip b/kernel.hip
--- a/kernel.hip
+++ b/kernel.hip
@@ -306,6 +306,13 @@
 #define LDS_WAIT() asm volatile("s_waitcnt lgkmcnt(0)" ::: "memory")
 #define VM_WAIT() asm volatile("s_waitcnt vmcnt(0)" ::: "memory")
 
+
+#ifndef PROBE_DUP
+#define PROBE_DUP 0u
+#endif
+__device__ __forceinline__ int opaque_int(int v) { asm volatile("" : "+s"(v)); return v; }
+#define NREP(n) ((((PROBE_DUP) >> (n)) & 1u) ? opaque_int(2) : 1)
+
 #define XB_TMO      128
 #define XB_XCNT(j)  (256  + 64 * (j))
 #define XB_XSUB(j)  (1280 + 64 * (j))
@@ -802,6 +809,9 @@
 }
 typedef short v4i16_t __attribute__((ext_vector_type(4)));
 __device__ __forceinline__ s16x4 vtr(const LAS unsigned char* p) { return __builtin_bit_cast(s16x4, __builtin_amdgcn_ds_read_tr16_b64_v4i16((LAS v4i16_t*)p)); }
+#define LBAR() asm volatile("s_waitcnt lgkmcnt(0)\n\ts_barrier" ::: "memory")
+__device__ __forceinline__ float xhalf_max(float v) { auto rr = __builtin_amdgcn_permlane32_swap(__float_as_uint(v), __float_as_uint(v), false, false); return fmaxf(__uint_as_float(rr[0]), __uint_as_float(rr[1])); }
+__device__ __forceinline__ float xhalf_sum(float v) { auto rr = __builtin_amdgcn_permlane32_swap(__float_as_uint(v), __float_as_uint(v), false, false); return __uint_as_float(rr[0]) + __uint_as_float(rr[1]); }
 __device__ __forceinline__ int crow(int r, int hi) { return (r & 3) + 8 * (r >> 2) + 4 * hi; }
 __device__ __forceinline__ bf16x8 pack8(const f32x16& p, int s8) {
     v4u w; w.x = pg8::cvt_pk_bf16(p[s8 + 0], p[s8 + 1]); w.y = pg8::cvt_pk_bf16(p[s8 + 2], p[s8 + 3]); w.z = pg8::cvt_pk_bf16(p[s8 + 4], p[s8 + 5]); w.w = pg8::cvt_pk_bf16(p[s8 + 6], p[s8 + 7]);
@@ -827,7 +837,7 @@
       for (int kk = 0; kk < 6; ++kk) qf[kk] = *(const bf16x8*)(qp + 16 * kk); }
     f32x16 o0 = {}, o1 = {}; float mrun = -1e30f, lrun = 0.f;
     PA_STORE(0);
-    __syncthreads();
+    LBAR();
     const int aoffk = r32 * PA_KROW + (hi << 4);
     const int g = lane >> 4, i16 = lane & 15, hg = g >> 1;
     const int voff = PA_VOFF + (4 * hg + (i16 >> 2)) * PA_VROW + ((16 * (g & 1) + 4 * (i16 & 3)) << 1);
@@ -836,22 +846,30 @@
         if (kt + 1 < NT) PA_LOAD(kt + 1);
         if (64 * kt <= q0w + 31) {
             f32x16 p0 = {}, p1 = {};
-#pragma unroll
-            for (int kk = 0; kk < 6; ++kk) {
-                const bf16x8 a0 = *(const LAS bf16x8*)(L + bufo + aoffk + 32 * kk), a1 = *(const LAS bf16x8*)(L + bufo + aoffk + 32 * PA_KROW + 32 * kk);
-                p0 = __builtin_amdgcn_mfma_f32_32x32x16_bf16(a0, qf[kk], p0, 0, 0, 0); p1 = __builtin_amdgcn_mfma_f32_32x32x16_bf16(a1, qf[kk], p1, 0, 0, 0); }
+            { bf16x8 ka[12];
+#pragma unroll
+              for (int kk = 0; kk < 6; ++kk) { ka[2 * kk] = *(const LAS bf16x8*)(L + bufo + aoffk + 32 * kk); ka[2 * kk + 1] = *(const LAS bf16x8*)(L + bufo + aoffk + 32 * PA_KROW + 32 * kk); }
+#pragma unroll
+              for (int kk = 0; kk < 6; ++kk) { p0 = __builtin_amdgcn_mfma_f32_32x32x16_bf16(ka[2 * kk], qf[kk], p0, 0, 0, 0); p1 = __builtin_amdgcn_mfma_f32_32x32x16_bf16(ka[2 * kk + 1], qf[kk], p1, 0, 0, 0); } }
+            s16x4 vlo[8], vhi[8];
+#pragma unroll
+            for (int hf = 0; hf < 2; ++hf)
+#pragma unroll
+                for (int s = 0; s < 2; ++s)
+#pragma unroll
+                    for (int dt = 0; dt < 2; ++dt) { const int a0 = bufo + voff + (32 * hf + 16 * s) * PA_VROW + 64 * dt; vlo[(hf * 2 + s) * 2 + dt] = vtr(L + a0); vhi[(hf * 2 + s) * 2 + dt] = vtr(L + a0 + 8 * PA_VROW); }
             if (64 * kt + 63 > q0w) { const int qq = q0w + r32;
 #pragma unroll
                 for (int r = 0; r < 16; ++r) { const int key = 64 * kt + crow(r, hi); if (key > qq) p0[r] = -INFINITY; if (key + 32 > qq) p1[r] = -INFINITY; } }
             float mt = fmaxf(p0[0], p1[0]);
 #pragma unroll
             for (int r = 1; r < 16; ++r) mt = fmaxf(mt, fmaxf(p0[r], p1[r]));
-            mt = fmaxf(mt, __shfl_xor(mt, 32));
+            mt = xhalf_max(mt);
             const float mnew = fmaxf(mrun, mt), alpha = __builtin_amdgcn_exp2f(mrun - mnew); mrun = mnew;
             float rs = 0.f;
 #pragma unroll
             for (int r = 0; r < 16; ++r) { p0[r] = __builtin_amdgcn_exp2f(p0[r] - mnew); p1[r] = __builtin_amdgcn_exp2f(p1[r] - mnew); rs += p0[r] + p1[r]; }
-            rs += __shfl_xor(rs, 32); lrun = lrun * alpha + rs;
+            rs = xhalf_sum(rs); lrun = lrun * alpha + rs;
 #pragma unroll
             for (int r = 0; r < 16; ++r) { o0[r] *= alpha; o1[r] *= alpha; }
 #pragma unroll
@@ -859,13 +877,12 @@
 #pragma unroll
                 for (int s = 0; s < 2; ++s) { const bf16x8 pb = pack8(hf ? p1 : p0, 8 * s);
 #pragma unroll
-                    for (int dt = 0; dt < 2; ++dt) { const int a0 = bufo + voff + (32 * hf + 16 * s) * PA_VROW + 64 * dt, a1 = a0 + 8 * PA_VROW;
-                        const s16x4 lo = vtr(L + a0), hh = vtr(L + a1);
+                    for (int dt = 0; dt < 2; ++dt) { const s16x4 lo = vlo[(hf * 2 + s) * 2 + dt], hh = vhi[(hf * 2 + s) * 2 + dt];
                         const bf16x8 va = {lo[0], lo[1], lo[2], lo[3], hh[0], hh[1], hh[2], hh[3]};
                         if (dt == 0) o0 = __builtin_amdgcn_mfma_f32_32x32x16_bf16(va, pb, o0, 0, 0, 0); else o1 = __builtin_amdgcn_mfma_f32_32x32x16_bf16(va, pb, o1, 0, 0, 0); } }
         }
         if (kt + 1 < NT) PA_STORE(((kt + 1) & 1) * PA_BUF);
-        __syncthreads();
+        LBAR();
     }
 #undef PA_LOAD
 #undef PA_STORE
@@ -885,9 +902,14 @@
     int tid = threadIdx.x; asm volatile("" : "+v"(tid));
     const int lane = tid & 63, wid = __builtin_amdgcn_readfirstlane(tid >> 6), r32 = lane & 31, hi = lane >> 5, b = unit >> 3, sp = unit & 7;
     LAS unsigned char* L = F.lds; LAS float* qn = (LAS float*)(L + DT_QN); LAS float* ml = (LAS float*)(L + DT_ML);
+    const f32x4* dummy = (const f32x4*)WS_PTR(float, WS_DUMMY);
+    LAS int* pidl = (LAS int*)(L + DT_ML + 2048);
+    if (tid < 8) pidl[tid] = ptab[b * 64 + sp * 8 + tid];
+    __syncthreads();
     f32x4 st0[9], st1[9];
     const int wofs = (tid >> 6) * DT_ROW + (tid & 63) * 8, wofr = (tid >> 3) * DT_ROW + 512 + (tid & 7) * 8;
-#define DT_LOAD(tl, st) do { const int pid = ptab[b * 64 + sp * 8 + ((tl) >> 1)]; const f32x4* pc = (const f32x4*)(cckv + ((size_t)pid * 128 + ((tl) & 1) * 64) * 256); const f32x4* pr = (const f32x4*)(ckr + ((size_t)pid * 128 + ((tl) & 1) * 64) * 32); \
+#define DT_LOAD(tl, st) do { const int t_ = (tl); const bool real_ = t_ < 16; const int pid = pidl[real_ ? (t_ >> 1) : 0]; \
+        const f32x4* pc = real_ ? (const f32x4*)(cckv + ((size_t)pid * 128 + (t_ & 1) * 64) * 256) : dummy; const f32x4* pr = real_ ? (const f32x4*)(ckr + ((size_t)pid * 128 + (t_ & 1) * 64) * 32) : dummy; \
         _Pragma("unroll") for (int i = 0; i < 8; ++i) st[i] = __builtin_nontemporal_load(pc + tid + 512 * i); \
         st[8] = __builtin_nontemporal_load(pr + tid); } while (0)
 #define DT_STORE(bufo, st) do { _Pragma("unroll") for (int i = 0; i < 8; ++i) { v2u w_; w_.x = pg8::cvt_pk_bf16(st[i][0], st[i][1]); w_.y = pg8::cvt_pk_bf16(st[i][2], st[i][3]); *(LAS v2u*)(L + (bufo) + wofs + i * 8 * DT_ROW) = w_; } \
@@ -914,39 +936,49 @@
           for (int t = 0; t < 4; ++t) { const int q = t * 8 + hh; *(LAS bf16*)(L + DT_QOFF + q * DT_ROW + r * 2) = (bf16)f2bf(av[t]);
               if (sp == 0) QD[((size_t)b * 32 + q) * 288 + r] = av[t]; } } }
     DT_STORE(0, st0);
-    __syncthreads();
+    LBAR();
     DT_LOAD(2, st0);
+    bf16x8 qf[18];
+#pragma unroll
+    for (int kk = 0; kk < 18; ++kk) qf[kk] = *(const LAS bf16x8*)(L + DT_QOFF + (lane & 31) * DT_ROW + ((lane >> 5) << 4) + 32 * kk);
     const int kh = wid & 1, dq = wid >> 1, g = lane >> 4, i16 = lane & 15, hg = g >> 1;
     f32x16 o0 = {}, o1 = {}; float mrun = -1e30f, lrun = 0.f;
-    const int arow = (32 * kh + r32) * DT_ROW + (hi << 4), qrow = DT_QOFF + r32 * DT_ROW + (hi << 4);
+    const int arow = (32 * kh + r32) * DT_ROW + (hi << 4);
     const int voff = (32 * kh + 4 * hg + (i16 >> 2)) * DT_ROW + ((64 * dq + 16 * (g & 1) + 4 * (i16 & 3)) << 1);
-#define DT_ITER(tl, bufo, bufn, stn) do { \
+#define DT_ITER(tl, bufo, bufn, stn, DOSTORE, DOLOAD) do { \
         f32x16 p = {}; \
-_Pragma("unroll 6") \
-        for (int kk = 0; kk < 18; ++kk) { const bf16x8 a = *(const LAS bf16x8*)(L + bufo + arow + 32 * kk), qv = *(const LAS bf16x8*)(L + qrow + 32 * kk); \
-            p = __builtin_amdgcn_mfma_f32_32x32x16_bf16(a, qv, p, 0, 0, 0); } \
+_Pragma("unroll") \
+        for (int g6 = 0; g6 < 3; ++g6) { bf16x8 ka[6]; \
+_Pragma("unroll") \
+            for (int j = 0; j < 6; ++j) ka[j] = *(const LAS bf16x8*)(L + bufo + arow + 32 * (6 * g6 + j)); \
+_Pragma("unroll") \
+            for (int j = 0; j < 6; ++j) p = __builtin_amdgcn_mfma_f32_32x32x16_bf16(ka[j], qf[6 * g6 + j], p, 0, 0, 0); } \
+        s16x4 vlo[4], vhi[4]; \
+_Pragma("unroll") \
+        for (int s = 0; s < 2; ++s) \
+_Pragma("unroll") \
+            for (int dt = 0; dt < 2; ++dt) { const int a0 = bufo + voff + 16 * s * DT_ROW + 64 * dt; vlo[2 * s + dt] = vtr(L + a0); vhi[2 * s + dt] = vtr(L + a0 + 8 * DT_ROW); } \
         float mt = p[0]; \
 _Pragma("unroll") \
         for (int r = 1; r < 16; ++r) mt = fmaxf(mt, p[r]); \
-        mt = fmaxf(mt, __shfl_xor(mt, 32)); \
+        mt = xhalf_max(mt); \
         const float mnew = fmaxf(mrun, mt), alpha = __builtin_amdgcn_exp2f(mrun - mnew); mrun = mnew; \
         float rs = 0.f; \
 _Pragma("unroll") \
         for (int r = 0; r < 16; ++r) { p[r] = __builtin_amdgcn_exp2f(p[r] - mnew); rs += p[r]; } \
-        rs += __shfl_xor(rs, 32); lrun = lrun * alpha + rs; \
+        rs = xhalf_sum(rs); lrun = lrun * alpha + rs; \
 _Pragma("unroll") \
         for (int r = 0; r < 16; ++r) { o0[r] *= alpha; o1[r] *= alpha; } \
 _Pragma("unroll") \
         for (int s = 0; s < 2; ++s) { const bf16x8 pb = pack8(p, 8 * s); \
 _Pragma("unroll") \
-            for (int dt = 0; dt < 2; ++dt) { const int a0 = bufo + voff + 16 * s * DT_ROW + 64 * dt, a1 = a0 + 8 * DT_ROW; \
-                const s16x4 lo = vtr(L + a0), hh = vtr(L + a1); \
+            for (int dt = 0; dt < 2; ++dt) { const s16x4 lo = vlo[2 * s + dt], hh = vhi[2 * s + dt]; \
                 const bf16x8 va = {lo[0], lo[1], lo[2], lo[3], hh[0], hh[1], hh[2], hh[3]}; \
                 if (dt == 0) o0 = __builtin_amdgcn_mfma_f32_32x32x16_bf16(va, pb, o0, 0, 0, 0); else o1 = __builtin_amdgcn_mfma_f32_32x32x16_bf16(va, pb, o1, 0, 0, 0); } } \
-        if ((tl) + 1 < 16) DT_STORE(bufn, stn); \
-        __syncthreads(); \
-        if ((tl) + 3 < 16) DT_LOAD((tl) + 3, stn); } while (0)
-    for (int tl = 0; tl < 16; tl += 2) { DT_ITER(tl, 0, DT_TILE, st1); DT_ITER(tl + 1, DT_TILE, 0, st0); }
+        if (DOSTORE) DT_STORE(bufn, stn); \
+        LBAR(); \
+        if (DOLOAD) DT_LOAD((tl) + 3, stn); } while (0)
+    for (int tl = 0; tl < 16; tl += 2) { DT_ITER(tl, 0, DT_TILE, st1, (tl) + 1 < 16, true); DT_ITER(tl + 1, DT_TILE, 0, st0, (tl) + 2 < 16, true); }
 #undef DT_ITER
 #undef DT_LOAD
 #undef DT_STORE
@@ -970,12 +1002,20 @@
 __device__ __forceinline__ void dcombine_unit(Frame& F, const Args& A, int b) {
     const float* PART = WS_PTR(float, WS_PART) + (size_t)b * NSPLIT * PART_F; const float* QD = WS_PTR(float, WS_QD) + (size_t)b * 32 * 288; bf16* OP = WS_PTR(bf16, WS_OP);
     const float* ckv = F.out + O_CKV + (size_t)(MP + 4 * b) * 256; const float* kr = F.out + O_KR + (size_t)(MP + 4 * b) * 32; const float* w_uv = (const float*)A.in[28];
-    const int tid = F.tid; LAS float* lat = (LAS float*)F.lds; LAS float* sn = lat + 8192; LAS float* ck = sn + 128;
-    for (int i = tid; i < 1024; i += 512) ck[i] = ckv[i];
-    if (tid < 128) { const int q = tid >> 2, s = tid & 3; const float* qd = QD + q * 288; const float* cr = ckv + s * 256; const float* krr = kr + s * 32; float a = 0.f;
-        for (int r = 0; r < 256; ++r) a += qd[r] * cr[r];
-        for (int i = 0; i < 32; ++i) a += qd[256 + i] * krr[i];
-        sn[tid] = (s <= (q >> 3)) ? a : -INFINITY; }
+    int tid = threadIdx.x; asm volatile("" : "+v"(tid));
+    LAS float* lat = (LAS float*)F.lds; LAS float* sn = lat + 8192; LAS float* ck = sn + 128; LAS float* qd = ck + 1152;
+    for (int i = tid; i < 1024; i += 512) ck[(i >> 8) * 288 + (i & 255)] = ckv[i];
+    if (tid < 128) ck[(tid >> 5) * 288 + 256 + (tid & 31)] = kr[tid];
+    for (int i = tid; i < 32 * 288; i += 512) qd[(i / 288) * 289 + (i % 288)] = QD[i];
+    __syncthreads();
+    { const int q = tid >> 4, part = tid & 15; float a[4] = {0.f, 0.f, 0.f, 0.f};
+#pragma unroll
+      for (int i = 0; i < 18; ++i) { const int r = part * 18 + i; const float x = qd[q * 289 + r];
+#pragma unroll
+          for (int s = 0; s < 4; ++s) a[s] += x * ck[s * 288 + r]; }
+#pragma unroll
+      for (int s = 0; s < 4; ++s) { float v = a[s]; v += __shfl_xor(v, 1); v += __shfl_xor(v, 2); v += __shfl_xor(v, 4); v += __shfl_xor(v, 8); a[s] = v; }
+      if (part < 4) sn[q * 4 + part] = (part <= (q >> 3)) ? a[part] : -INFINITY; }
     __syncthreads();
     { const int q = tid & 31, dvg = tid >> 5; float mk[NSPLIT], ms = -1e30f;
 #pragma unroll
@@ -989,19 +1029,29 @@
 #pragma unroll
       for (int s = 0; s < 4; ++s) { pn[s] = __builtin_amdgcn_exp2f(pn[s] - ms); ls += pn[s]; }
       const float rl = 1.0f / ls;
-#pragma unroll 4
-      for (int j = 0; j < 16; ++j) { const int dv = dvg * 16 + j; float acc = 0.f;
-#pragma unroll
-          for (int s = 0; s < NSPLIT; ++s) acc += wg[s] * PART[(size_t)s * PART_F + dv * 32 + q];
-#pragma unroll
-          for (int s = 0; s < 4; ++s) acc += pn[s] * ck[s * 256 + dv];
-          lat[q * 256 + dv] = acc * rl; } }
+#pragma unroll 1
+      for (int j0 = 0; j0 < 16; j0 += 4) { float pv[4][NSPLIT];
+#pragma unroll
+          for (int j = 0; j < 4; ++j)
+#pragma unroll
+              for (int s = 0; s < NSPLIT; ++s) pv[j][s] = PART[(size_t)s * PART_F + (dvg * 16 + j0 + j) * 32 + q];
+#pragma unroll
+          for (int j = 0; j < 4; ++j) { const int dv = dvg * 16 + j0 + j; float acc = 0.f;
+#pragma unroll
+              for (int s = 0; s < NSPLIT; ++s) acc += wg[s] * pv[j][s];
+#pragma unroll
+              for (int s = 0; s < 4; ++s) acc += pn[s] * ck[s * 288 + dv];
+              lat[q * 256 + dv] = acc * rl; } } }
     __syncthreads();
     { const int hh = tid >> 6, v = tid & 63; float a[4] = {0.f, 0.f, 0.f, 0.f};
-#pragma unroll 4
-      for (int r = 0; r < 256; ++r) { const float w = w_uv[((size_t)r * 8 + hh) * 64 + v];
-#pragma unroll
-          for (int t = 0; t < 4; ++t) a[t] += w * lat[(t * 8 + hh) * 256 + r]; }
+#pragma unroll 1
+      for (int r0 = 0; r0 < 256; r0 += 32) { float w[32];
+#pragma unroll
+          for (int i = 0; i < 32; ++i) w[i] = w_uv[((size_t)(r0 + i) * 8 + hh) * 64 + v];
+#pragma unroll
+          for (int i = 0; i < 32; ++i)
+#pragma unroll
+              for (int t = 0; t < 4; ++t) a[t] += w[i] * lat[(t * 8 + hh) * 256 + r0 + i]; }
 #pragma unroll
       for (int t = 0; t < 4; ++t) OP[(size_t)(MP + 4 * b + t) * DM + hh * 64 + v] = (bf16)f2bf(a[t]); }
     __syncthreads();
@@ -1011,11 +1061,11 @@
 #pragma unroll 1
     for (int part = 0; part < 2; ++part) {
 #ifndef ATT_NO_D
-        if ((part == 0) == dfirst) { for (int du = F.bx; du < 128 * NSPLIT; du += F.G) dattn_unit(F, A, du); }
+        if ((part == 0) == dfirst) { for (int rd = 0; rd < NREP(17); ++rd) for (int du = F.bx; du < 128 * NSPLIT; du += F.G) dattn_unit(F, A, du); }
         else
 #endif
 #ifndef ATT_NO_P
-        { for (int pr2 = 2 * F.bx; pr2 < 512; pr2 += 2 * F.G) {
+        { for (int rp = 0; rp < NREP(18); ++rp) for (int pr2 = 2 * F.bx; pr2 < 512; pr2 += 2 * F.G) {
 #pragma unroll 1
                    for (int e = 0; e < 2; ++e) { const int pr = pr2 >> 1, bh = pr >> 4, s = pr & 15; pattn_unit(F, bh >> 3, bh & 7, e ? s : 31 - s); } } }
 #else
@@ -1028,11 +1078,6 @@
 #define PHMASK 0xFFFFFFFFu
 #endif
 #define EN(n) (((PHMASK) >> (n)) & 1u)
-#ifndef PROBE_DUP
-#define PROBE_DUP 0u
-#endif
-__device__ __forceinline__ int opaque_int(int v) { asm volatile("" : "+s"(v)); return v; }
-#define NREP(n) ((((PROBE_DUP) >> (n)) & 1u) ? opaque_int(2) : 1)
 #define REPSEAM(n) do { if (rep_ + 1 < NREP(n) && args.use_bar) xcd_barrier(bar); } while (0)
 #ifndef MK_ONE_LAUNCH
 #define MK_ONE_LAUNCH 1
@@ -1057,9 +1102,9 @@
     const float* norm_g = (const float*)args.in[12];
 
     if (EN(0) && RUN(0)) { for (int rep_ = 0; rep_ < NREP(0); ++rep_) { FRESH(); p0_prologue(F, args); REPSEAM(0); } SEAM(0); }
-    if (EN(1) && RUN(1)) { pg8::Gemm g{WS_PTR(bf16, WS_SC), WS_PTR(bf16, WS_ADAT), 256, MODLD, DM, DM, DM}; pg8::StaticOrder S; S.init(256, MODLD, F.G, F.bx);
+    if (EN(1) && RUN(1)) { for (int rep_ = 0; rep_ < NREP(1); ++rep_) { pg8::Gemm g{WS_PTR(bf16, WS_SC), WS_PTR(bf16, WS_ADAT), 256, MODLD, DM, DM, DM}; pg8::StaticOrder S; S.init(256, MODLD, F.G, F.bx);
         pg8::EpiMod E{MOD, (const float*)args.in[11]};
-        pg8::gemm_phase<pg8::EpiMod, pg8::StaticOrder, true, true>(ring, g, S, E); SEAM(1); }
+        pg8::gemm_phase<pg8::EpiMod, pg8::StaticOrder, true, true>(ring, g, S, E); REPSEAM(1); } SEAM(1); }
     for (int i = 0; i < 4; ++i) {
         const int pb = 2 + 10 * i, l = i >> 1, f = i & 1;
         const float* src_p = (i == 0) ? xin_p : X; const float* src_s = (i == 0) ? xin_s : X;
@@ -1085,16 +1130,16 @@
             if (RUN(pb + 5)) { if (l == 0) { if (EN(7)) for (int rep_ = 0; rep_ < NREP(7); ++rep_) { FRESH(); even_mid_phase(F, args); REPSEAM(7); } } else { if (EN(8)) for (int rep_ = 0; rep_ < NREP(8); ++rep_) { FRESH(); odd_thin_phase(F, args); REPSEAM(8); } } SEAM(pb + 5); }
             if (RUN(pb + 6)) { FRESH();
                 if (l == 0) { if (EN(9)) gla_g2_phase(F); }
-                else { if (EN(10)) { pg8::Gemm g{WS_PTR(bf16, WS_CQN), WS_PTR(bf16, WS_WUQ), MT, 768, args.k_q, args.k_q, args.k_q}; pg8::StaticOrder S; S.init(MT, 768, F.G, F.bx);
+                else { for (int rep_ = 0; rep_ < NREP(10); ++rep_) { if (EN(10)) { pg8::Gemm g{WS_PTR(bf16, WS_CQN), WS_PTR(bf16, WS_WUQ), MT, 768, args.k_q, args.k_q, args.k_q}; pg8::StaticOrder S; S.init(MT, 768, F.G, F.bx);
                          pg8::EpiQ E{WS_PTR(bf16, WS_Q), WS_PTR(float, WS_RT)};
                          pg8::gemm_phase<pg8::EpiQ, pg8::StaticOrder, true, true>(ring, g, S, E); }
                        __syncthreads();
                        if (EN(16)) { const int nkv = opaque_int(1024), mkv = opaque_int(MP); pg8::Gemm g{WS_PTR(bf16, WS_CKVB), WS_PTR(bf16, WS_WKV), mkv, nkv, args.k_kv, args.k_kv, args.k_kv}; pg8::StaticOrder S; S.init(mkv, nkv, F.G, F.bx);
                          pg8::EpiPlain E{WS_PTR(bf16, WS_KV), nkv};
-                         pg8::gemm_phase<pg8::EpiPlain, pg8::StaticOrder, true, true>(ring, g, S, E); } }
+                         pg8::gemm_phase<pg8::EpiPlain, pg8::StaticOrder, true, true>(ring, g, S, E); } REPSEAM(10); } }
                 SEAM(pb + 6); }
             if (RUN(pb + 7)) { if (l == 0) { if (EN(11)) for (int rep_ = 0; rep_ < NREP(11); ++rep_) { FRESH(); for (int u = F.bx; u < 1024; u += F.G) gla_g3_unit(F, args, u); REPSEAM(11); } } else { if (EN(12)) for (int rep_ = 0; rep_ < NREP(12); ++rep_) { FRESH(); attn_phase(F, args); REPSEAM(12); } } SEAM(pb + 7); }
-            if (RUN(pb + 8)) { FRESH(); if (l == 1) { if (EN(13)) for (int b = F.bx; b < 128; b += F.G) dcombine_unit(F, args, b); SEAM(pb + 8); } }
+            if (RUN(pb + 8)) { FRESH(); if (l == 1) { if (EN(13)) for (int rep_ = 0; rep_ < NREP(13); ++rep_) { for (int b = F.bx; b < 128; b += F.G) dcombine_unit(F, args, b); REPSEAM(13); } SEAM(pb + 8); } }
             if (EN(14) && RUN(pb + 9)) { for (int rep_ = 0; rep_ < NREP(14); ++rep_) {
                 { pg8::Gemm g{OP, WS_PTR(bf16, l ? WS_ODOUT : WS_EVOUT), MP, DM, DM, DM, DM}; pg8::StaticOrder S; S.init(MP, DM, F.G, F.bx);
                   pg8::EpiRes E{X, X, rep_ ? WS_PTR(float, WS_DUMMY) : X, modl + 5 * DM, 1.0f};
@@ -1106,7 +1151,7 @@
                 REPSEAM(14); } SEAM(pb + 9); }
         }
     }
-    if (EN(15) && RUN(42)) { FRESH(); final_phase(F, X, (const float*)args.in[34], F.out + O_Y, WS_PTR(float, WS_SLAB), 11, MOD + 9216 + 8 * DM, 0.5f); }
+    if (EN(15) && RUN(42)) { for (int rep_ = 0; rep_ < NREP(15); ++rep_) { FRESH(); final_phase(F, X, (const float*)args.in[34], F.out + O_Y, WS_PTR(float, WS_SLAB), 11, MOD + 9216 + 8 * DM, 0.5f); REPSEAM(15); } }
 #undef RUN
 #undef SEAM
 }
```

After: 2.803 ms. -5.2%, faster.
